# Performance work log

Measured on AMD Instinct MI355X. Metric: run time of the kernel, lower is better.

Reference implementation:

```python
"""Hybrid bidirectional encoder trunk (DEPTH layers) applied to two request groups with shared weights.

Inputs: x_prompt (BATCH, SEQ, D_MODEL), x_sample (DEC_BATCH, DEC_SEQ, D_MODEL), then the weights.
Outputs: (y_prompt (BATCH, SEQ, D_MODEL), y_sample (DEC_BATCH, DEC_SEQ, D_MODEL)).

Per layer (sandwich RMSNorm around every sub-layer):
  x += 1/2 * post(SwiGLU_1(pre(x)))
  x += post(Mixer(pre(x)))   Mixer = parallel {bidirectional RG-LRU, bidirectional S5, dilated window attention}
  x += 1/2 * post(SwiGLU_2(pre(x)))
"""
import math
import numpy as np
import jax
import jax.numpy as jnp
from jax import lax

D_MODEL = 2048
BATCH = 4
SEQ = 2048
DEPTH = 2
DEC_BATCH = 1
DEC_SEQ = 16384

LRU_WIDTH = D_MODEL // 2
LRU_BLOCKS = 16
LRU_BLOCK_W = LRU_WIDTH // LRU_BLOCKS
LRU_CONV_W = 4
LRU_C = 8.0
S5_WIDTH = D_MODEL // 2
S5_GROUP_CH = 16
S5_GROUPS = S5_WIDTH // S5_GROUP_CH
S5_STATE = 64
HEAD_DIM = 64
ATT_GROUPS = ((128, 1), (512, 4), (2048, 16))
N_ATT_GROUPS = 3
ATT_WIDTH = 3 * D_MODEL // 4
ATT_HEADS = ATT_WIDTH // HEAD_DIM
HEADS_PER_GROUP = ATT_HEADS // N_ATT_GROUPS
ATT_OUT = HEADS_PER_GROUP * HEAD_DIM
Q_BLOCK = 128
REL_BUCKETS = 32
REL_MAX_DIST = 1024
D_FF = 11 * D_MODEL // 4
N_NORMS = 6
N_IN = 2 * LRU_WIDTH + S5_WIDTH + 3 * ATT_WIDTH + 3 * D_MODEL
RMS_EPS = 1e-6
NEG_INF = -1e30


def _t5_buckets(rel):
    half = REL_BUCKETS // 2
    max_exact = half // 2
    sign = (rel > 0).astype(np.int32) * half
    n = np.abs(rel)
    large = max_exact + (np.log(np.maximum(n, 1) / max_exact)
                         / np.log(REL_MAX_DIST / max_exact) * (half - max_exact)).astype(np.int32)
    large = np.minimum(large, half - 1)
    return sign + np.where(n < max_exact, n, large)


def _rmsnorm(x, g):
    x32 = x.astype(jnp.float32)
    y = x32 * lax.rsqrt(jnp.mean(x32 * x32, axis=-1, keepdims=True) + RMS_EPS)
    return (y * g.astype(jnp.float32)).astype(x.dtype)


def _swiglu(h, w1, w3, w2):
    return (jax.nn.silu(h @ w1) * (h @ w3)) @ w2


def _centred_dwconv(x, w, b):
    T = x.shape[1]
    left = LRU_CONV_W // 2
    xp = jnp.pad(x, ((0, 0), (left, LRU_CONV_W - 1 - left), (0, 0)))
    y = b
    for kk in range(LRU_CONV_W):
        y = y + xp[:, kk:kk + T] * w[kk]
    return y


def _linear_combine(e1, e2):
    a1, b1 = e1
    a2, b2 = e2
    return a1 * a2, a2 * b1 + b2


def _complex_combine(e1, e2):
    ar1, ai1, br1, bi1 = e1
    ar2, ai2, br2, bi2 = e2
    return (ar2 * ar1 - ai2 * ai1, ar2 * ai1 + ai2 * ar1,
            ar2 * br1 - ai2 * bi1 + br2, ar2 * bi1 + ai2 * br1 + bi2)


def _rglru_direction(xc, wa, ba, wx, bx, lam, reverse):
    B, T, W = xc.shape
    xb = xc.reshape(B, T, LRU_BLOCKS, LRU_BLOCK_W)
    r = jax.nn.sigmoid(jnp.einsum('btni,nij->btnj', xb, wa).reshape(B, T, W) + ba)
    i = jax.nn.sigmoid(jnp.einsum('btni,nij->btnj', xb, wx).reshape(B, T, W) + bx)
    log_a = -LRU_C * r * jax.nn.softplus(-lam.astype(jnp.float32))
    a = jnp.exp(log_a)
    b = jnp.sqrt(-jnp.expm1(2.0 * log_a)) * (i * xc)
    _, h = lax.associative_scan(_linear_combine, (a, b), axis=1, reverse=reverse)
    return h


def _s5_direction(u, lam_re, lam_im, log_dt, b_re, b_im, c_re, c_im, reverse):
    B, T, _ = u.shape
    lr = lam_re.astype(jnp.float32)
    li = lam_im.astype(jnp.float32)
    dt = jnp.exp(log_dt.astype(jnp.float32))[:, None]
    mag = jnp.exp(lr * dt)
    ar = mag * jnp.cos(li * dt)
    ai = mag * jnp.sin(li * dt)
    den = lr * lr + li * li
    cr = ((ar - 1.0) * lr + ai * li) / den
    ci = (ai * lr - (ar - 1.0) * li) / den
    bbr = cr[..., None] * b_re - ci[..., None] * b_im
    bbi = cr[..., None] * b_im + ci[..., None] * b_re
    ug = u.reshape(B, T, S5_GROUPS, S5_GROUP_CH)
    bur = jnp.einsum('btgc,gpc->btgp', ug, bbr)
    bui = jnp.einsum('btgc,gpc->btgp', ug, bbi)
    arb = jnp.broadcast_to(ar, bur.shape)
    aib = jnp.broadcast_to(ai, bur.shape)
    _, _, xr, xi = lax.associative_scan(_complex_combine, (arb, aib, bur, bui), axis=1, reverse=reverse)
    y = jnp.einsum('btgp,gcp->btgc', xr, c_re) - jnp.einsum('btgp,gcp->btgc', xi, c_im)
    return y.reshape(B, T, S5_WIDTH)


def _dilated_attention(q, k, v, rel_bias):
    B, T, H, Dh = q.shape
    n_blk = T // Q_BLOCK
    q = q * (HEAD_DIM ** -0.5)
    specs = []
    for g, (window, dil) in enumerate(ATT_GROUPS):
        n_side = (window // 2) // dil
        offs = dil * np.arange(-n_side, n_side + 1)
        hs = slice(g * HEADS_PER_GROUP, (g + 1) * HEADS_PER_GROUP)
        bias = rel_bias[_t5_buckets(offs)][:, hs].T.astype(jnp.float32)
        specs.append((offs, bias, q[:, :, hs], k[:, :, hs], v[:, :, hs]))

    def block(i):
        pos = i * Q_BLOCK + jnp.arange(Q_BLOCK)
        outs, lses = [], []
        for offs, bias, qg, kg, vg in specs:
            idx = pos[:, None] + offs[None, :]
            valid = (idx >= 0) & (idx < T)
            idx = jnp.clip(idx, 0, T - 1)
            qb = lax.dynamic_slice_in_dim(qg, i * Q_BLOCK, Q_BLOCK, axis=1)
            kb = jnp.take(kg, idx, axis=1)
            vb = jnp.take(vg, idx, axis=1)
            s = jnp.einsum('bqhd,bqjhd->bhqj', qb, kb).astype(jnp.float32) + bias[None, :, None, :]
            s = jnp.where(valid[None, None], s, NEG_INF)
            lse = jax.nn.logsumexp(s, axis=-1)
            p = jnp.exp(s - lse[..., None])
            outs.append(jnp.einsum('bhqj,bqjhd->bqhd', p, vb.astype(jnp.float32)))
            lses.append(lse)
        wts = jnp.transpose(jax.nn.softmax(jnp.stack(lses, axis=-1), axis=-1), (0, 2, 1, 3))
        o = jnp.sum(jnp.stack(outs, axis=-1) * wts[..., None, :], axis=-1)
        return o.reshape(B, Q_BLOCK, ATT_OUT).astype(q.dtype)

    y = lax.map(block, jnp.arange(n_blk))
    return jnp.transpose(y, (1, 0, 2, 3)).reshape(B, T, ATT_OUT)


def _mixer(h, w_in, conv_w, conv_b, lru_wa, lru_ba, lru_wx, lru_bx, lru_L,
           lam_re, lam_im, log_dt, b_re, b_im, c_re, c_im, s5_d, glu_w, glu_b,
           w_br_lru, w_br_s5, w_br_att, w_out, rel_bias):
    B, T, _ = h.shape
    z = h @ w_in
    cuts = np.cumsum([LRU_WIDTH, LRU_WIDTH, S5_WIDTH, ATT_WIDTH, ATT_WIDTH, ATT_WIDTH, D_MODEL, D_MODEL])
    xl, gl, u, q, k, v, ga, gb, gc = jnp.split(z, [int(c) for c in cuts], axis=-1)
    xc = _centred_dwconv(xl, conv_w, conv_b).astype(jnp.float32)
    y_lru = (_rglru_direction(xc, lru_wa[0], lru_ba[0], lru_wx[0], lru_bx[0], lru_L[0], False)
             + _rglru_direction(xc, lru_wa[1], lru_ba[1], lru_wx[1], lru_bx[1], lru_L[1], True))
    y_lru = y_lru.astype(h.dtype) * jax.nn.gelu(gl)
    u32 = u.astype(jnp.float32)
    y = (_s5_direction(u32, lam_re[0], lam_im[0], log_dt[0], b_re[0], b_im[0], c_re[0], c_im[0], False)
         + _s5_direction(u32, lam_re[1], lam_im[1], log_dt[1], b_re[1], b_im[1], c_re[1], c_im[1], True)
         + s5_d * u32)
    y1 = jax.nn.gelu(y)
    y_s5 = (y1 * jax.nn.sigmoid(y1 @ glu_w + glu_b)).astype(h.dtype)
    y_att = _dilated_attention(q.reshape(B, T, ATT_HEADS, HEAD_DIM), k.reshape(B, T, ATT_HEADS, HEAD_DIM),
                               v.reshape(B, T, ATT_HEADS, HEAD_DIM), rel_bias)
    m = (jax.nn.sigmoid(ga) * (y_lru @ w_br_lru)
         + jax.nn.sigmoid(gb) * (y_s5 @ w_br_s5)
         + jax.nn.sigmoid(gc) * (y_att @ w_br_att))
    return m @ w_out


def _trunk(x, params):
    (norm_g, w_in, lru_conv_w, lru_conv_b, lru_wa, lru_ba, lru_wx, lru_bx, lru_L,
     s5_lam_re, s5_lam_im, s5_log_dt, s5_b_re, s5_b_im, s5_c_re, s5_c_im, s5_d, s5_glu_w, s5_glu_b,
     rel_bias, w_br_lru, w_br_s5, w_br_att, w_out, ffn_w1, ffn_w3, ffn_w2) = params
    for l in range(DEPTH):
        g = norm_g[l]
        h = _rmsnorm(x, g[0])
        x = x + 0.5 * _rmsnorm(_swiglu(h, ffn_w1[l, 0], ffn_w3[l, 0], ffn_w2[l, 0]), g[1])
        h = _rmsnorm(x, g[2])
        mix = _mixer(h, w_in[l], lru_conv_w[l], lru_conv_b[l], lru_wa[l], lru_ba[l], lru_wx[l], lru_bx[l], lru_L[l],
                     s5_lam_re[l], s5_lam_im[l], s5_log_dt[l], s5_b_re[l], s5_b_im[l], s5_c_re[l], s5_c_im[l],
                     s5_d[l], s5_glu_w[l], s5_glu_b[l], w_br_lru[l], w_br_s5[l], w_br_att[l], w_out[l], rel_bias)
        x = x + _rmsnorm(mix, g[3])
        h = _rmsnorm(x, g[4])
        x = x + 0.5 * _rmsnorm(_swiglu(h, ffn_w1[l, 1], ffn_w3[l, 1], ffn_w2[l, 1]), g[5])
    return x


def setup_inputs(seed: int = 0) -> dict:
    key = jax.random.key(seed)
    ks = jax.random.split(key, 32)
    f32 = jnp.float32
    L, D = DEPTH, D_MODEL

    def nrm(k, shape, scale):
        return jax.random.normal(k, shape, f32) * scale

    x_prompt = nrm(ks[0], (BATCH, SEQ, D), 1.0)
    x_sample = nrm(ks[1], (DEC_BATCH, DEC_SEQ, D), 1.0)
    norm_g = 1.0 + nrm(ks[2], (L, N_NORMS, D), 0.02)
    w_in = nrm(ks[3], (L, D, N_IN), D ** -0.5)
    lru_conv_w = nrm(ks[4], (L, LRU_CONV_W, LRU_WIDTH), LRU_CONV_W ** -0.5)
    lru_conv_b = nrm(ks[5], (L, LRU_WIDTH), 0.01)
    lru_wa = nrm(ks[6], (L, 2, LRU_BLOCKS, LRU_BLOCK_W, LRU_BLOCK_W), LRU_BLOCK_W ** -0.5)
    lru_ba = nrm(ks[7], (L, 2, LRU_WIDTH), 0.01)
    lru_wx = nrm(ks[8], (L, 2, LRU_BLOCKS, LRU_BLOCK_W, LRU_BLOCK_W), LRU_BLOCK_W ** -0.5)
    lru_bx = nrm(ks[9], (L, 2, LRU_WIDTH), 0.01)
    a_init = jax.random.uniform(ks[10], (L, 2, LRU_WIDTH), f32, 0.9, 0.999) ** (1.0 / LRU_C)
    lru_L = jnp.log(a_init) - jnp.log1p(-a_init)
    n_idx = jnp.arange(S5_STATE, dtype=f32)
    s5_lam_re = -0.5 + nrm(ks[11], (L, 2, S5_GROUPS, S5_STATE), 0.02)
    s5_lam_im = jnp.pi * n_idx + nrm(ks[12], (L, 2, S5_GROUPS, S5_STATE), 0.02)
    s5_log_dt = jax.random.uniform(ks[13], (L, 2, S5_GROUPS), f32, math.log(1e-3), math.log(1e-1))
    s5_b_re = nrm(ks[14], (L, 2, S5_GROUPS, S5_STATE, S5_GROUP_CH), (2 * S5_GROUP_CH) ** -0.5)
    s5_b_im = nrm(ks[15], (L, 2, S5_GROUPS, S5_STATE, S5_GROUP_CH), (2 * S5_GROUP_CH) ** -0.5)
    s5_c_re = nrm(ks[16], (L, 2, S5_GROUPS, S5_GROUP_CH, S5_STATE), 0.5)
    s5_c_im = nrm(ks[17], (L, 2, S5_GROUPS, S5_GROUP_CH, S5_STATE), 0.5)
    s5_d = nrm(ks[18], (L, S5_WIDTH), 1.0)
    s5_glu_w = nrm(ks[19], (L, S5_WIDTH, S5_WIDTH), S5_WIDTH ** -0.5)
    s5_glu_b = nrm(ks[20], (L, S5_WIDTH), 0.01)
    rel_bias = nrm(ks[21], (REL_BUCKETS, ATT_HEADS), 0.5)
    w_br_lru = nrm(ks[22], (L, LRU_WIDTH, D), LRU_WIDTH ** -0.5)
    w_br_s5 = nrm(ks[23], (L, S5_WIDTH, D), S5_WIDTH ** -0.5)
    w_br_att = nrm(ks[24], (L, ATT_OUT, D), ATT_OUT ** -0.5)
    w_out = nrm(ks[25], (L, D, D), D ** -0.5)
    ffn_w1 = nrm(ks[26], (L, 2, D, D_FF), D ** -0.5)
    ffn_w3 = nrm(ks[27], (L, 2, D, D_FF), D ** -0.5)
    ffn_w2 = nrm(ks[28], (L, 2, D_FF, D), D_FF ** -0.5)
    return {'x_prompt': x_prompt, 'x_sample': x_sample, 'norm_g': norm_g, 'w_in': w_in,
            'lru_conv_w': lru_conv_w, 'lru_conv_b': lru_conv_b, 'lru_wa': lru_wa, 'lru_ba': lru_ba,
            'lru_wx': lru_wx, 'lru_bx': lru_bx, 'lru_L': lru_L,
            's5_lam_re': s5_lam_re, 's5_lam_im': s5_lam_im, 's5_log_dt': s5_log_dt,
            's5_b_re': s5_b_re, 's5_b_im': s5_b_im, 's5_c_re': s5_c_re, 's5_c_im': s5_c_im,
            's5_d': s5_d, 's5_glu_w': s5_glu_w, 's5_glu_b': s5_glu_b, 'rel_bias': rel_bias,
            'w_br_lru': w_br_lru, 'w_br_s5': w_br_s5, 'w_br_att': w_br_att, 'w_out': w_out,
            'ffn_w1': ffn_w1, 'ffn_w3': ffn_w3, 'ffn_w2': ffn_w2}


def reference(x_prompt, x_sample, norm_g, w_in, lru_conv_w, lru_conv_b, lru_wa, lru_ba, lru_wx, lru_bx, lru_L,
              s5_lam_re, s5_lam_im, s5_log_dt, s5_b_re, s5_b_im, s5_c_re, s5_c_im, s5_d, s5_glu_w, s5_glu_b,
              rel_bias, w_br_lru, w_br_s5, w_br_att, w_out, ffn_w1, ffn_w3, ffn_w2):
    params = (norm_g, w_in, lru_conv_w, lru_conv_b, lru_wa, lru_ba, lru_wx, lru_bx, lru_L,
              s5_lam_re, s5_lam_im, s5_log_dt, s5_b_re, s5_b_im, s5_c_re, s5_c_im, s5_d, s5_glu_w, s5_glu_b,
              rel_bias, w_br_lru, w_br_s5, w_br_att, w_out, ffn_w1, ffn_w3, ffn_w2)
    y_prompt = _trunk(x_prompt, params)
    y_sample = _trunk(x_sample, params)
    return (y_prompt, y_sample)
```

## Files before the change

kernel.hip:

```cpp
#include <hip/hip_runtime.h>
#include <hip/hip_cooperative_groups.h>
#include <cstdio>
namespace cg = cooperative_groups;

#ifndef PROBE2
#define PROBE2 0
#endif
#define PREP(bit) for (int _r = 0; _r < (((PROBE2 >> (bit)) & 1) ? 2 : 1); ++_r)
#ifndef ONE_LAUNCH
#define ONE_LAUNCH 1
#endif

#define LAS __attribute__((address_space(3)))
typedef unsigned short bf16_t;
typedef short bf16x8 __attribute__((ext_vector_type(8)));
typedef float f32x4 __attribute__((ext_vector_type(4)));
typedef unsigned u32x4 __attribute__((ext_vector_type(4)));
typedef unsigned u32x2 __attribute__((ext_vector_type(2)));

constexpr int DM = 2048, MT = 24576, DFF = 5632, NSUB = MT / 16, NCHK = MT / 64;
constexpr float RMS_EPS = 1e-6f;
constexpr int LDS_BYTES = 147456;
constexpr int LDX = 2048 + 64;

constexpr size_t MiB = (size_t)1 << 20;
constexpr size_t SM_G = 0, SM_Y = 8 * MiB, SM_APOW = 24 * MiB, SM_BBAR = 26 * MiB, SM_KD = 27 * MiB, SM_LWT = 29 * MiB,
                 SM_SA = 30 * MiB, SM_SH = 33 * MiB, SM_CIN = 36 * MiB, SM_LSE = 39 * MiB, SM_RS = 41 * MiB + 512 * 1024, SM_BAR = 41 * MiB + 768 * 1024;
constexpr size_t WS_W = 42 * MiB, WS_H = 122 * MiB, WS_BIG = 222 * MiB, WS_END = 918 * MiB;
constexpr size_t B_XL = WS_BIG, B_GL = WS_BIG + 48 * MiB, B_A2 = WS_BIG + 96 * MiB, B_Q = WS_BIG + 192 * MiB, B_K = WS_BIG + 264 * MiB,
                 B_V = WS_BIG + 336 * MiB, B_GA = WS_BIG + 408 * MiB, B_GB = WS_BIG + 504 * MiB, B_GC = WS_BIG + 600 * MiB;
constexpr size_t B_HID = WS_BIG, B_Y = B_GA, B_Y1 = B_K, B_YATT = B_K + 48 * MiB, B_M = B_A2;
constexpr size_t O_S = 0, O_YS5 = 96 * MiB;
constexpr size_t W_13 = 0, W_2 = (size_t)11264 * LDX;
constexpr size_t W_IN = 0, W_GLU = (size_t)13824 * LDX, W_BRL = W_GLU + 1048576, W_BRS = W_BRL + 2097152, W_BRA = W_BRS + 2097152, W_OUT = W_BRA + 1048576;

struct Params { const float* in[29]; float* out; unsigned char* ws; int ph_lo, ph_hi; };

__device__ const unsigned char BUCKET[3][132] = {
 {11,11,11,11,11,11,11,11,11,11,11,11,11,11,11,10,10,10,10,10,10,10,10,10,10,10,10,10,10,10,10,10,10,10,10,10,10,10,9,9,9,9,9,9,9,9,9,9,9,9,8,8,8,8,8,8,8,7,6,5,4,3,2,1,0,17,18,19,20,21,22,23,24,24,24,24,24,24,24,25,25,25,25,25,25,25,25,25,25,25,25,26,26,26,26,26,26,26,26,26,26,26,26,26,26,26,26,26,26,26,26,26,26,26,27,27,27,27,27,27,27,27,27,27,27,27,27,27,27,0,0,0},
 {13,13,13,13,13,13,13,13,13,13,13,13,13,13,13,13,13,13,13,13,13,13,13,12,12,12,12,12,12,12,12,12,12,12,12,12,12,12,12,12,12,12,11,11,11,11,11,11,11,11,11,11,10,10,10,10,10,10,9,9,9,8,8,4,0,20,24,24,25,25,25,26,26,26,26,26,26,27,27,27,27,27,27,27,27,27,27,28,28,28,28,28,28,28,28,28,28,28,28,28,28,28,28,28,28,28,29,29,29,29,29,29,29,29,29,29,29,29,29,29,29,29,29,29,29,29,29,29,29,0,0,0},
 {15,15,15,15,15,15,15,15,15,15,15,15,15,15,15,15,15,15,15,15,15,15,15,15,15,15,15,15,15,15,14,14,14,14,14,14,14,14,14,14,14,14,14,14,14,13,13,13,13,13,13,13,13,13,12,12,12,12,12,11,11,10,10,9,0,25,26,26,27,27,28,28,28,28,28,29,29,29,29,29,29,29,29,29,30,30,30,30,30,30,30,30,30,30,30,30,30,30,30,31,31,31,31,31,31,31,31,31,31,31,31,31,31,31,31,31,31,31,31,31,31,31,31,31,31,31,31,31,31,0,0,0}};

__device__ __forceinline__ unsigned cvt_pk_bf16(float lo, float hi) { unsigned r; asm("v_cvt_pk_bf16_f32 %0, %1, %2" : "=v"(r) : "v"(lo), "v"(hi)); return r; }
__device__ __forceinline__ bf16_t f2bf(float f) { return (bf16_t)(cvt_pk_bf16(f, 0.f) & 0xffffu); }
__device__ __forceinline__ float bf2f(bf16_t b) { return __uint_as_float(((unsigned)b) << 16); }
__device__ __forceinline__ float bflo(unsigned w) { return __uint_as_float(w << 16); }
__device__ __forceinline__ float bfhi(unsigned w) { return __uint_as_float(w & 0xffff0000u); }
__device__ __forceinline__ float sigm(float x) { return __builtin_amdgcn_rcpf(1.0f + __expf(-x)); }
__device__ __forceinline__ float silu(float x) { return x * sigm(x); }
__device__ __forceinline__ float gelu_t(float x) { return x * sigm(1.5957691216057308f * (x + 0.044715f * x * x * x)); }
__device__ __forceinline__ float wave_sum(float v) {
#pragma unroll
    for (int o = 32; o >= 1; o >>= 1) v += __shfl_xor(v, o);
    return v;
}

__device__ __forceinline__ int ltid() { int t = threadIdx.x; asm volatile("" : "+v"(t)); return t; }
__device__ __forceinline__ int lbid() { int b = blockIdx.x; asm volatile("" : "+s"(b)); return b; }

typedef float f32x2 __attribute__((ext_vector_type(2)));
__device__ __forceinline__ f32x2 exp2_2(f32x2 v) { f32x2 r; r.x = __builtin_amdgcn_exp2f(v.x); r.y = __builtin_amdgcn_exp2f(v.y); return r; }
__device__ __forceinline__ f32x2 rcp_2(f32x2 v) { f32x2 r; r.x = __builtin_amdgcn_rcpf(v.x); r.y = __builtin_amdgcn_rcpf(v.y); return r; }
__device__ __forceinline__ f32x2 swiglu2(f32x2 a, f32x2 b, float rn, float r2) { const f32x2 q = rcp_2(exp2_2(a * rn) + 1.0f); return (a * b) * (q * r2); }
__device__ __forceinline__ f32x2 gelu2(f32x2 v) { const f32x2 z = v * ((v * v) * (-0.10294324f) + (-2.3022082f)); return v * rcp_2(exp2_2(z) + 1.0f); }
__device__ __forceinline__ f32x2 sigm2(f32x2 a, float rn) { return rcp_2(exp2_2(a * rn) + 1.0f); }

constexpr int BM = 256, BK = 64, HALF = 128, HTB = HALF * BK * 2, NXCD = 8, WGM = 4;
__device__ __forceinline__ int lds_byte(int r, int c) { const int st = (r >> 4) * 2 + (c >> 5), rr = r & 15, cc = c & 31, ob = rr * 64 + cc * 2; return st * 1024 + (ob ^ (((ob >> 9) & 1) << 5)); }
__device__ __forceinline__ void stage_rc(int b, int& R, int& C) { const int st = b / 1024, sb = b % 1024, swz = sb ^ (((sb >> 9) & 1) << 5); R = (st >> 1) * 16 + swz / 64; C = (st & 1) * 32 + (swz % 64) / 2; }
__device__ __forceinline__ int perm32(int rho) { const int n = rho >> 4, i = rho & 15; return 8 * (i >> 2) + 4 * n + (i & 3); }

struct Unit { int pm, pn, b; };
struct Gemm { const bf16_t* A; const bf16_t* Bt; int lda, ldb, K, nM, nN, nb; size_t sA, sB; };
struct Order {
    int nM, nN, nwg, tot, G, c, nb;
    __device__ void init(const Gemm& g, int G_, int c_) { nM = g.nM; nN = g.nN; nwg = nM * nN; nb = g.nb; tot = nwg * nb; G = G_; c = c_; }
    __device__ bool next(int i, Unit& u) const {
        const long L = (long)i * G + c; if (L >= tot) return false;
        if (nb > 1) { const int b = (int)(L / nwg), rem = (int)(L % nwg); u.b = b; u.pm = rem % nM; u.pn = rem / nM; return true; }
        int wgid = (int)L; { const int q = nwg / NXCD, r = nwg % NXCD, xcd = wgid % NXCD, off = wgid / NXCD; wgid = (xcd < r ? xcd * (q + 1) : r * (q + 1) + (xcd - r) * q) + off; }
        const int nig = WGM * nN, gid = wgid / nig, fm = gid * WGM, gsz = (nM - fm) < WGM ? (nM - fm) : WGM;
        u.pm = fm + ((wgid % nig) % gsz); u.pn = (wgid % nig) / gsz; u.b = 0; return true;
    }
};

__device__ __forceinline__ unsigned hw_xcc_id() { return (unsigned)__builtin_amdgcn_s_getreg((3 << 11) | 20) & 0xFu; }
template <class Epi, bool DYN = false>
__device__ __forceinline__ void gemm_phase(LAS unsigned char* lds, const Gemm g, const Epi& E, unsigned* ctr = nullptr) {
    Order S; S.init(g, (int)gridDim.x, lbid());
    const int tid = ltid(), wid = __builtin_amdgcn_readfirstlane(tid >> 6), lane = tid & 63, wr = wid >> 2, wc = wid & 3, fr = lane & 15, fq = lane >> 4;
    const int K = g.K, nt = K / BK;
    unsigned voffA[2], voffB[2];
#pragma unroll
    for (int i = 0; i < 2; ++i) { int R, C; stage_rc(tid * 16 + i * 8192, R, C); const int Rb = Epi::PERM ? ((R & ~31) + perm32(R & 31)) : R;
        voffA[i] = (unsigned)(R * g.lda + C) * 2u; voffB[i] = (unsigned)(Rb * g.ldb + C) * 2u; }
    const size_t kstep = (size_t)(BK * 2);
    const size_t hstepA = (size_t)HALF * g.lda * 2, hstepB = (size_t)HALF * g.ldb * 2;
    const size_t tstepA = 2 * hstepA, tstepB = 2 * hstepB;
    const unsigned ldsw = (unsigned)wid * 1024u;
    const int aoff = lds_byte(wr * 64 + fr, fq * 8), boff = lds_byte(wc * 32 + fr, fq * 8);
#define PG8_SA(b, h) (((b) * 2 + (h)) * HTB)
#define PG8_SB(b, h) ((4 + (b) * 2 + (h)) * HTB)
#define PG8_STAGE(bufoff, gbase, voff) do { _Pragma("unroll") for (int _i = 0; _i < 2; ++_i) \
        __builtin_amdgcn_global_load_lds((const unsigned*)((const char*)(gbase) + (voff)[_i]), (LAS unsigned*)(lds + (bufoff) + ldsw + _i * 8192), 16, 0, 0); } while (0)
#define PG8_LDA(dst, b, h) do { _Pragma("unroll") for (int m = 0; m < 4; ++m) _Pragma("unroll") for (int k = 0; k < 2; ++k) dst[m][k] = *(const LAS bf16x8*)(lds + PG8_SA(b, h) + aoff + m * 2048 + k * 1024); } while (0)
#define PG8_LDB(dst, b, h) do { _Pragma("unroll") for (int n = 0; n < 2; ++n) _Pragma("unroll") for (int k = 0; k < 2; ++k) dst[n][k] = *(const LAS bf16x8*)(lds + PG8_SB(b, h) + boff + n * 2048 + k * 1024); } while (0)
#define PG8_MMA(ai, bj, At, Bt) do { __builtin_amdgcn_s_setprio(1); _Pragma("unroll") for (int m = 0; m < 4; ++m) _Pragma("unroll") for (int n = 0; n < 2; ++n) _Pragma("unroll") for (int k = 0; k < 2; ++k) \
        acc[ai][bj][m][n] = __builtin_amdgcn_mfma_f32_16x16x32_bf16(Bt[n][k], At[m][k], acc[ai][bj][m][n], 0, 0, 0); __builtin_amdgcn_s_setprio(0); } while (0)
#define PG8_WAIT_V(n) asm volatile("s_waitcnt vmcnt(" #n ")" ::: "memory")
#define PG8_WAIT_L(n) asm volatile("s_waitcnt lgkmcnt(" #n ")" ::: "memory")
#define PG8_BAR __builtin_amdgcn_s_barrier()
#define PG8_SCHED __builtin_amdgcn_sched_barrier(0)
    Unit cur, nxt; int ui = 0;
    LAS int* slot = (LAS int*)(lds + 131072 + 64);
    const int xcd = (int)(hw_xcc_id() & 7u); int ticket = 0;
    auto rng_cnt = [&](int x) { const int q = S.nwg / NXCD, r = S.nwg % NXCD; return q + (x < r ? 1 : 0); };
    auto rng_start = [&](int x) { const int q = S.nwg / NXCD, r = S.nwg % NXCD; return x < r ? x * (q + 1) : r * (q + 1) + (x - r) * q; };
    auto decode = [&](int wgid, Unit& u) { const int nig = WGM * S.nN, gid = wgid / nig, fm = gid * WGM, gsz = (S.nM - fm) < WGM ? (S.nM - fm) : WGM; u.pm = fm + ((wgid % nig) % gsz); u.pn = (wgid % nig) / gsz; u.b = 0; };
    auto issue = [&]() { if (tid == 0) ticket = (int)__hip_atomic_fetch_add(ctr + xcd * 16, 1u, __ATOMIC_RELAXED, __HIP_MEMORY_SCOPE_AGENT); };
    auto publish = [&](int si) { if (tid == 0) { int wg = -1;
            if (ticket < rng_cnt(xcd)) wg = rng_start(xcd) + ticket;
            else { for (int k = 1; k < 8; ++k) { const int x2 = (xcd + k) & 7; const int t2 = (int)__hip_atomic_fetch_add(ctr + x2 * 16, 1u, __ATOMIC_RELAXED, __HIP_MEMORY_SCOPE_AGENT); if (t2 < rng_cnt(x2)) { wg = rng_start(x2) + t2; break; } } }
            slot[si] = wg; } };
    if (DYN) { issue(); publish(0); __syncthreads(); const int w0 = __builtin_amdgcn_readfirstlane(slot[0]); if (w0 < 0) return; decode(w0, cur); issue(); }
    else if (!S.next(0, cur)) return;
    f32x4 acc[2][2][4][2];
#pragma unroll
    for (int a = 0; a < 2; ++a)
#pragma unroll
        for (int b = 0; b < 2; ++b)
#pragma unroll
            for (int m = 0; m < 4; ++m)
#pragma unroll
                for (int n = 0; n < 2; ++n) acc[a][b][m][n] = (f32x4){0.f, 0.f, 0.f, 0.f};
    bf16x8 At[4][2], B0[2][2], B1[2][2];
    const char* cA = (const char*)(g.A + (size_t)cur.b * g.sA) + (size_t)cur.pm * tstepA; const char* cB = (const char*)(g.Bt + (size_t)cur.b * g.sB) + (size_t)cur.pn * tstepB;
    float pre[8];
    E.prefetch(pre, cur, wr, fr);
    PG8_STAGE(PG8_SB(0, 0), cB, voffB); PG8_STAGE(PG8_SA(0, 0), cA, voffA); PG8_STAGE(PG8_SB(0, 1), cB + hstepB, voffB); PG8_STAGE(PG8_SA(0, 1), cA + hstepA, voffA);
    if (wr == 1) PG8_BAR;
    PG8_WAIT_V(4); PG8_BAR;
    PG8_STAGE(PG8_SB(1, 0), cB + kstep, voffB); PG8_STAGE(PG8_SA(1, 0), cA + kstep, voffA); PG8_STAGE(PG8_SB(1, 1), cB + hstepB + kstep, voffB);
    PG8_WAIT_V(6); PG8_BAR;
    for (;;) {
        bool has_next = DYN ? false : S.next(ui + 1, nxt);
        const char* nA = has_next ? (const char*)(g.A + (size_t)nxt.b * g.sA) + (size_t)nxt.pm * tstepA : cA; const char* nB = has_next ? (const char*)(g.Bt + (size_t)nxt.b * g.sB) + (size_t)nxt.pn * tstepB : cB;
        for (int t = 0; t < nt; t += 2) {
            const bool last = (t == nt - 2);
            if (DYN && last) { const int nw = __builtin_amdgcn_readfirstlane(slot[(ui + 1) & 1]); has_next = nw >= 0;
                if (has_next) { decode(nw, nxt); nA = (const char*)g.A + (size_t)nxt.pm * tstepA; nB = (const char*)g.Bt + (size_t)nxt.pn * tstepB; } }
            const char* a1 = cA + (size_t)(t + 1) * kstep;
            const char* a2 = last ? nA : cA + (size_t)(t + 2) * kstep; const char* b2 = last ? nB : cB + (size_t)(t + 2) * kstep;
            const char* a3 = a2 + kstep; const char* b3 = b2 + kstep;
            PG8_LDB(B0, 0, 0); PG8_SCHED; PG8_LDA(At, 0, 0); PG8_STAGE(PG8_SA(1, 1), a1 + hstepA, voffA);
            PG8_WAIT_L(8); PG8_BAR; PG8_WAIT_L(0); PG8_MMA(0, 0, At, B0); PG8_BAR; PG8_SCHED;
            PG8_LDB(B1, 0, 1); PG8_STAGE(PG8_SB(0, 0), b2, voffB);
            PG8_BAR; PG8_WAIT_L(0); PG8_MMA(0, 1, At, B1); PG8_BAR;
            PG8_LDA(At, 0, 1); PG8_STAGE(PG8_SA(0, 0), a2, voffA);
            PG8_BAR; PG8_WAIT_L(0); PG8_MMA(1, 0, At, B0); PG8_BAR; PG8_SCHED;
            PG8_STAGE(PG8_SB(0, 1), b2 + hstepB, voffB);
            PG8_WAIT_V(6); PG8_BAR; PG8_MMA(1, 1, At, B1); PG8_BAR;
            PG8_LDB(B0, 1, 0); PG8_SCHED; PG8_LDA(At, 1, 0); PG8_STAGE(PG8_SA(0, 1), a2 + hstepA, voffA);
            PG8_WAIT_L(8); PG8_BAR; PG8_WAIT_L(0); PG8_MMA(0, 0, At, B0); PG8_BAR; PG8_SCHED;
            PG8_LDB(B1, 1, 1); PG8_STAGE(PG8_SB(1, 0), b3, voffB);
            PG8_BAR; PG8_WAIT_L(0); PG8_MMA(0, 1, At, B1); PG8_BAR;
            PG8_LDA(At, 1, 1); PG8_STAGE(PG8_SA(1, 0), a3, voffA);
            PG8_BAR; PG8_WAIT_L(0); PG8_MMA(1, 0, At, B0); PG8_BAR; PG8_SCHED;
            if (DYN && t == 0) publish((ui + 1) & 1);
            PG8_STAGE(PG8_SB(1, 1), b3 + hstepB, voffB);
            PG8_WAIT_V(6); PG8_BAR; PG8_MMA(1, 1, At, B1); PG8_BAR;
        }
        E(acc, cur, wr, wc, fr, fq, pre);
        if (!has_next) break;
#pragma unroll
        for (int a = 0; a < 2; ++a)
#pragma unroll
            for (int b = 0; b < 2; ++b)
#pragma unroll
                for (int m = 0; m < 4; ++m)
#pragma unroll
                    for (int n = 0; n < 2; ++n) acc[a][b][m][n] = (f32x4){0.f, 0.f, 0.f, 0.f};
        cur = nxt; cA = nA; cB = nB; ++ui;
        if (DYN) issue();
        E.prefetch(pre, cur, wr, fr);
    }
    PG8_WAIT_V(0);
    if (wr == 0) PG8_BAR;
    PG8_BAR;
#undef PG8_SA
#undef PG8_SB
#undef PG8_STAGE
#undef PG8_LDA
#undef PG8_LDB
#undef PG8_MMA
#undef PG8_WAIT_V
#undef PG8_WAIT_L
#undef PG8_BAR
#undef PG8_SCHED
}

#define GAS __attribute__((address_space(1)))
__device__ __forceinline__ u32x4 gld16(const void* p) { return *(const GAS u32x4*)(unsigned long long)p; }
__device__ __forceinline__ void gst16(void* p, u32x4 v) { *(GAS u32x4*)(unsigned long long)p = v; }
__device__ __forceinline__ void gst16nt(void* p, u32x4 v) { __builtin_nontemporal_store(v, (GAS u32x4*)(unsigned long long)p); }
typedef const f32x4 (&AccRef)[2][2][4][2];
__device__ __forceinline__ u32x4 pack8(f32x4 v0, f32x4 v1) { u32x4 w; w.x = cvt_pk_bf16(v0[0], v0[1]); w.y = cvt_pk_bf16(v0[2], v0[3]); w.z = cvt_pk_bf16(v1[0], v1[1]); w.w = cvt_pk_bf16(v1[2], v1[3]); return w; }
__device__ __forceinline__ void unpack8(u32x4 w, f32x4& v0, f32x4& v1) { v0 = (f32x4){bflo(w.x), bfhi(w.x), bflo(w.y), bfhi(w.y)}; v1 = (f32x4){bflo(w.z), bfhi(w.z), bflo(w.w), bfhi(w.w)}; }

struct EpiSwiglu {
    static constexpr bool PERM = true; bf16_t* O; const float* rs;
    __device__ __forceinline__ void prefetch(float (&pre)[8], const Unit& u, int wr, int fr) const {
#pragma unroll
        for (int i = 0; i < 8; ++i) pre[i] = rs[u.pm * BM + wr * 64 + fr + (i >> 2) * HALF + (i & 3) * 16]; }
    __device__ __forceinline__ void operator()(AccRef acc, const Unit& u, int wr, int wc, int fr, int fq, const float (&pre)[8]) const {
        const int row0 = u.pm * BM + wr * 64 + fr, col = u.pn * 128 + wc * 32 + 8 * fq;
#pragma unroll
        for (int ai = 0; ai < 2; ++ai)
#pragma unroll
            for (int m = 0; m < 4; ++m) {
                f32x4 v0, v1; const float r = pre[ai * 4 + m], rn = r * -1.4426950408889634f, r2 = r * r;
                { const f32x4 a0 = acc[ai][0][m][0], a1 = acc[ai][0][m][1], b0 = acc[ai][1][m][0], b1 = acc[ai][1][m][1];
                  const f32x2 o0 = swiglu2((f32x2){a0[0], a0[1]}, (f32x2){b0[0], b0[1]}, rn, r2), o1 = swiglu2((f32x2){a0[2], a0[3]}, (f32x2){b0[2], b0[3]}, rn, r2);
                  const f32x2 o2 = swiglu2((f32x2){a1[0], a1[1]}, (f32x2){b1[0], b1[1]}, rn, r2), o3 = swiglu2((f32x2){a1[2], a1[3]}, (f32x2){b1[2], b1[3]}, rn, r2);
                  v0 = (f32x4){o0.x, o0.y, o1.x, o1.y}; v1 = (f32x4){o2.x, o2.y, o3.x, o3.y}; }
                gst16nt(O + (size_t)(row0 + ai * HALF + m * 16) * DFF + col, pack8(v0, v1));
            }
    }
};
struct EpiBf16 {
    static constexpr bool PERM = true; bf16_t* O; int ldc;
    __device__ __forceinline__ void prefetch(float (&pre)[8], const Unit&, int, int) const {
#pragma unroll
        for (int i = 0; i < 8; ++i) pre[i] = 0.f; }
    __device__ __forceinline__ void operator()(AccRef acc, const Unit& u, int wr, int wc, int fr, int fq, const float (&pre)[8]) const {
        const int row0 = u.pm * BM + wr * 64 + fr, col0 = u.pn * BM + wc * 32 + 8 * fq;
#pragma unroll
        for (int ai = 0; ai < 2; ++ai)
#pragma unroll
            for (int m = 0; m < 4; ++m)
#pragma unroll
                for (int bj = 0; bj < 2; ++bj)
                    gst16(O + (size_t)(row0 + ai * HALF + m * 16) * ldc + col0 + bj * HALF, pack8(acc[ai][bj][m][0], acc[ai][bj][m][1]));
    }
};
struct EpiWin {
    static constexpr bool PERM = true; unsigned char* ws; const float* rs;
    __device__ __forceinline__ void prefetch(float (&pre)[8], const Unit& u, int wr, int fr) const {
#pragma unroll
        for (int i = 0; i < 8; ++i) pre[i] = rs[u.pm * BM + wr * 64 + fr + (i >> 2) * HALF + (i & 3) * 16]; }
    __device__ __forceinline__ void operator()(AccRef acc, const Unit& u, int wr, int wc, int fr, int fq, const float (&pre)[8]) const {
        const int pn = u.pn; int act, ld, cb; size_t base;
        if (pn < 4) { act = 0; ld = 1024; cb = pn * 256; base = B_XL; }
        else if (pn < 8) { act = 1; ld = 1024; cb = (pn - 4) * 256; base = B_GL; }
        else if (pn < 12) { act = 2; ld = 0; cb = (pn - 8) * 256; base = B_A2; }
        else if (pn < 18) { act = 3; ld = 1536; cb = (pn - 12) * 256; base = B_Q; }
        else if (pn < 24) { act = 0; ld = 1536; cb = (pn - 18) * 256; base = B_K; }
        else if (pn < 30) { act = 0; ld = 1536; cb = (pn - 24) * 256; base = B_V; }
        else if (pn < 38) { act = 4; ld = 2048; cb = (pn - 30) * 256; base = B_GA; }
        else if (pn < 46) { act = 4; ld = 2048; cb = (pn - 38) * 256; base = B_GB; }
        else { act = 4; ld = 2048; cb = (pn - 46) * 256; base = B_GC; }
        bf16_t* O = (bf16_t*)(ws + base);
        const int row0 = u.pm * BM + wr * 64 + fr, col0 = cb + wc * 32 + 8 * fq;
#pragma unroll
        for (int ai = 0; ai < 2; ++ai)
#pragma unroll
            for (int m = 0; m < 4; ++m)
#pragma unroll
                for (int bj = 0; bj < 2; ++bj) {
                    const int row = row0 + ai * HALF + m * 16, col = col0 + bj * HALF;
                    const float r = pre[ai * 4 + m]; f32x4 v0 = acc[ai][bj][m][0], v1 = acc[ai][bj][m][1];
                    if (act == 1) { v0 *= r; v1 *= r;
                        const f32x2 o0 = gelu2((f32x2){v0[0], v0[1]}), o1 = gelu2((f32x2){v0[2], v0[3]}), o2 = gelu2((f32x2){v1[0], v1[1]}), o3 = gelu2((f32x2){v1[2], v1[3]});
                        v0 = (f32x4){o0.x, o0.y, o1.x, o1.y}; v1 = (f32x4){o2.x, o2.y, o3.x, o3.y}; }
                    else if (act == 4) { const float rn = r * -1.4426950408889634f;
                        const f32x2 o0 = sigm2((f32x2){v0[0], v0[1]}, rn), o1 = sigm2((f32x2){v0[2], v0[3]}, rn), o2 = sigm2((f32x2){v1[0], v1[1]}, rn), o3 = sigm2((f32x2){v1[2], v1[3]}, rn);
                        v0 = (f32x4){o0.x, o0.y, o1.x, o1.y}; v1 = (f32x4){o2.x, o2.y, o3.x, o3.y}; }
                    else { const float rr = act == 3 ? r * 0.125f : r; v0 *= rr; v1 *= rr; }
                    size_t off;
                    if (act == 2) off = ((size_t)(col >> 4) * NSUB + (row >> 4)) * 512 + (row & 15) * 16 + (col & 15);
                    else off = (size_t)row * ld + col;
                    gst16nt(O + off, pack8(v0, v1));
                }
    }
};
struct EpiS {
    static constexpr bool PERM = false; float* S;
    __device__ __forceinline__ void prefetch(float (&pre)[8], const Unit&, int, int) const {
#pragma unroll
        for (int i = 0; i < 8; ++i) pre[i] = 0.f; }
    __device__ __forceinline__ void operator()(AccRef acc, const Unit& u, int wr, int wc, int fr, int fq, const float (&pre)[8]) const {
        const int row0 = u.pm * BM + wr * 64 + fr, col0 = wc * 32 + 4 * fq;
        float* base = S + (size_t)u.b * NSUB * 256;
#pragma unroll
        for (int ai = 0; ai < 2; ++ai)
#pragma unroll
            for (int m = 0; m < 4; ++m)
#pragma unroll
                for (int bj = 0; bj < 2; ++bj)
#pragma unroll
                    for (int n = 0; n < 2; ++n)
                        *(f32x4*)(base + (size_t)(row0 + ai * HALF + m * 16) * 256 + col0 + bj * HALF + n * 16) = acc[ai][bj][m][n];
    }
};
struct EpiY {
    static constexpr bool PERM = true; bf16_t* Y1;
    __device__ __forceinline__ void prefetch(float (&pre)[8], const Unit&, int, int) const {
#pragma unroll
        for (int i = 0; i < 8; ++i) pre[i] = 0.f; }
    __device__ __forceinline__ void operator()(AccRef acc, const Unit& u, int wr, int wc, int fr, int fq, const float (&pre)[8]) const {
        const int row0 = u.pm * BM + wr * 64 + fr, n0 = wc * 32 + 8 * fq;
#pragma unroll
        for (int ai = 0; ai < 2; ++ai)
#pragma unroll
            for (int m = 0; m < 4; ++m)
#pragma unroll
                for (int bj = 0; bj < 2; ++bj) {
                    const int j = row0 + ai * HALF + m * 16, nn = n0 + bj * HALF, tok = j * 16 + (nn >> 4);
                    f32x4 v0 = acc[ai][bj][m][0], v1 = acc[ai][bj][m][1];
#pragma unroll
                    for (int q = 0; q < 4; ++q) { v0[q] = gelu_t(v0[q]); v1[q] = gelu_t(v1[q]); }
                    gst16(Y1 + (size_t)tok * 1024 + u.b * 16 + (nn & 15), pack8(v0, v1));
                }
    }
};
struct EpiGlu {
    static constexpr bool PERM = true; const bf16_t* Y1; bf16_t* O; const float* bias;
    __device__ __forceinline__ void prefetch(float (&pre)[8], const Unit&, int, int) const {
#pragma unroll
        for (int i = 0; i < 8; ++i) pre[i] = 0.f; }
    __device__ __forceinline__ void operator()(AccRef acc, const Unit& u, int wr, int wc, int fr, int fq, const float (&pre)[8]) const {
        const int row0 = u.pm * BM + wr * 64 + fr, col0 = u.pn * BM + wc * 32 + 8 * fq;
        f32x4 bv[2][2];
#pragma unroll
        for (int bj = 0; bj < 2; ++bj) { bv[bj][0] = *(const GAS f32x4*)(unsigned long long)(bias + col0 + bj * HALF); bv[bj][1] = *(const GAS f32x4*)(unsigned long long)(bias + col0 + bj * HALF + 4); }
#pragma unroll
        for (int ai = 0; ai < 2; ++ai) {
            u32x4 yv[4][2];
#pragma unroll
            for (int m = 0; m < 4; ++m)
#pragma unroll
                for (int bj = 0; bj < 2; ++bj) yv[m][bj] = gld16(Y1 + (size_t)(row0 + ai * HALF + m * 16) * 1024 + col0 + bj * HALF);
#pragma unroll
            for (int m = 0; m < 4; ++m)
#pragma unroll
                for (int bj = 0; bj < 2; ++bj) {
                    f32x4 y0, y1v; unpack8(yv[m][bj], y0, y1v);
                    f32x4 v0 = acc[ai][bj][m][0] + bv[bj][0], v1 = acc[ai][bj][m][1] + bv[bj][1];
#pragma unroll
                    for (int q = 0; q < 4; ++q) { v0[q] = y0[q] * sigm(v0[q]); v1[q] = y1v[q] * sigm(v1[q]); }
                    gst16(O + (size_t)(row0 + ai * HALF + m * 16) * 1024 + col0 + bj * HALF, pack8(v0, v1));
                }
        }
    }
};
template <bool FIRST> struct EpiMerge {
    static constexpr bool PERM = true; const bf16_t* Gt; bf16_t* Mo;
    __device__ __forceinline__ void prefetch(float (&pre)[8], const Unit&, int, int) const {
#pragma unroll
        for (int i = 0; i < 8; ++i) pre[i] = 0.f; }
    __device__ __forceinline__ void operator()(AccRef acc, const Unit& u, int wr, int wc, int fr, int fq, const float (&pre)[8]) const {
        const int row0 = u.pm * BM + wr * 64 + fr, col0 = u.pn * BM + wc * 32 + 8 * fq;
#pragma unroll
        for (int ai = 0; ai < 2; ++ai) {
            u32x4 gv[4][2], mv[4][2];
#pragma unroll
            for (int m = 0; m < 4; ++m)
#pragma unroll
                for (int bj = 0; bj < 2; ++bj) { const size_t off = (size_t)(row0 + ai * HALF + m * 16) * 2048 + col0 + bj * HALF;
                    gv[m][bj] = gld16(Gt + off); mv[m][bj] = FIRST ? (u32x4){0u, 0u, 0u, 0u} : gld16(Mo + off); }
#pragma unroll
            for (int m = 0; m < 4; ++m)
#pragma unroll
                for (int bj = 0; bj < 2; ++bj) { const size_t off = (size_t)(row0 + ai * HALF + m * 16) * 2048 + col0 + bj * HALF;
                    f32x4 g0, g1; unpack8(gv[m][bj], g0, g1);
                    f32x4 v0 = g0 * acc[ai][bj][m][0], v1 = g1 * acc[ai][bj][m][1];
                    if (!FIRST) { f32x4 p0, p1; unpack8(mv[m][bj], p0, p1); v0 += p0; v1 += p1; }
                    gst16(Mo + off, pack8(v0, v1)); }
        }
    }
};

__device__ void cvt_job(unsigned char* shm, const float* src, bf16_t* dst, int K, int N, int mode, const float* kscale = nullptr, int ldd = 0) {
    if (ldd == 0) ldd = K;
    bf16_t* T = (bf16_t*)shm;
    const int tid = ltid(), bid = lbid(), nkt = K / 64, nnt = N / 256, tot = nkt * nnt;
    for (int t = bid; t < tot; t += gridDim.x) {
        const int nti = t % nnt, kt = t / nnt;
        { const int k = tid >> 3, n8 = (tid & 7) * 8;
          const float* s = src + (size_t)(kt * 64 + k) * N + nti * 256 + n8; const float ks = kscale ? kscale[kt * 64 + k] : 1.0f;
          f32x4 v[8];
#pragma unroll
          for (int q = 0; q < 4; ++q) { v[2 * q] = *(const f32x4*)(s + q * 64); v[2 * q + 1] = *(const f32x4*)(s + q * 64 + 4); }
          asm volatile("" ::: "memory");
#pragma unroll
          for (int q = 0; q < 4; ++q)
#pragma unroll
              for (int j = 0; j < 4; ++j) { T[(q * 64 + n8 + j) * 72 + k] = f2bf(v[2 * q][j] * ks); T[(q * 64 + n8 + 4 + j) * 72 + k] = f2bf(v[2 * q + 1][j] * ks); } }
        __syncthreads();
#pragma unroll
        for (int q = 0; q < 4; ++q) { const int n = q * 64 + (tid >> 3), k8 = (tid & 7) * 8; const int nn = nti * 256 + n;
          const int drow = mode == 0 ? nn : ((nn >> 7) * 256 + (nn & 127) + (mode == 2 ? 128 : 0));
          *(u32x4*)(dst + (size_t)drow * ldd + kt * 64 + k8) = *(const u32x4*)(T + n * 72 + k8); }
        __syncthreads();
    }
}
__device__ void cvt_ffn(const Params& p, unsigned char* shm, int l, int sub) {
    bf16_t* W = (bf16_t*)(p.ws + WS_W); const size_t wo = (size_t)(l * 2 + sub) * DM * DFF;
    const float* gk = p.in[2] + (l * 6 + (sub ? 4 : 0)) * DM;
    cvt_job(shm, p.in[26] + wo, W + W_13, DM, DFF, 1, gk, LDX);
    cvt_job(shm, p.in[27] + wo, W + W_13, DM, DFF, 2, gk, LDX);
    cvt_job(shm, p.in[28] + wo, W + W_2, DFF, DM, 0);
}
__device__ void cvt_mixer(const Params& p, unsigned char* shm, int l) {
    bf16_t* W = (bf16_t*)(p.ws + WS_W);
    cvt_job(shm, p.in[3] + (size_t)l * DM * 13824, W + W_IN, DM, 13824, 0, p.in[2] + (l * 6 + 2) * DM, LDX);
    cvt_job(shm, p.in[19] + (size_t)l * 1024 * 1024, W + W_GLU, 1024, 1024, 0);
    cvt_job(shm, p.in[22] + (size_t)l * 1024 * DM, W + W_BRL, 1024, DM, 0);
    cvt_job(shm, p.in[23] + (size_t)l * 1024 * DM, W + W_BRS, 1024, DM, 0);
    cvt_job(shm, p.in[24] + (size_t)l * 512 * DM, W + W_BRA, 512, DM, 0);
    cvt_job(shm, p.in[25] + (size_t)l * DM * DM, W + W_OUT, DM, DM, 0);
}

__device__ void norm_rows(const Params& p, int mode, float scale, const float* gpost) {
    const int tid = ltid(), bid = lbid(), lane = tid & 63, wid = tid >> 6;
    bf16_t* X = (bf16_t*)(p.ws + WS_H); const bf16_t* Y = (const bf16_t*)(p.ws + B_Y); float* RS = (float*)(p.ws + SM_RS);
    for (int row = bid * 8 + wid; row < MT; row += gridDim.x * 8) {
        f32x4 xv[8];
        if (mode == 0) {
            const float* xr = row < 8192 ? p.in[0] + (size_t)row * DM : p.in[1] + (size_t)(row - 8192) * DM;
#pragma unroll
            for (int c = 0; c < 4; ++c) { xv[2 * c] = *(const f32x4*)(xr + (c * 64 + lane) * 8); xv[2 * c + 1] = *(const f32x4*)(xr + (c * 64 + lane) * 8 + 4); }
            asm volatile("" ::: "memory");
        } else {
            f32x4 yv[8]; float ss = 0.f; u32x4 xw[4], yw[4]; f32x4 gq[8];
#pragma unroll
            for (int c = 0; c < 4; ++c) { xw[c] = *(const u32x4*)(X + (size_t)row * LDX + (c * 64 + lane) * 8); yw[c] = *(const u32x4*)(Y + (size_t)row * DM + (c * 64 + lane) * 8); }
#pragma unroll
            for (int c = 0; c < 4; ++c) { gq[2 * c] = *(const f32x4*)(gpost + (c * 64 + lane) * 8); gq[2 * c + 1] = *(const f32x4*)(gpost + (c * 64 + lane) * 8 + 4); }
            asm volatile("" ::: "memory");
#pragma unroll
            for (int c = 0; c < 4; ++c) { unpack8(xw[c], xv[2 * c], xv[2 * c + 1]); unpack8(yw[c], yv[2 * c], yv[2 * c + 1]); }
#pragma unroll
            for (int c = 0; c < 8; ++c) ss += yv[c][0] * yv[c][0] + yv[c][1] * yv[c][1] + yv[c][2] * yv[c][2] + yv[c][3] * yv[c][3];
            ss = wave_sum(ss);
            const float rs = rsqrtf(ss * (1.0f / DM) + RMS_EPS) * scale;
#pragma unroll
            for (int c = 0; c < 4; ++c) { xv[2 * c] += yv[2 * c] * gq[2 * c] * rs; xv[2 * c + 1] += yv[2 * c + 1] * gq[2 * c + 1] * rs; }
        }
        if (mode == 2) {
#pragma unroll
            for (int c = 0; c < 4; ++c) { *(f32x4*)(p.out + (size_t)row * DM + (c * 64 + lane) * 8) = xv[2 * c]; *(f32x4*)(p.out + (size_t)row * DM + (c * 64 + lane) * 8 + 4) = xv[2 * c + 1]; }
        } else {
            float ss = 0.f;
#pragma unroll
            for (int c = 0; c < 8; ++c) ss += xv[c][0] * xv[c][0] + xv[c][1] * xv[c][1] + xv[c][2] * xv[c][2] + xv[c][3] * xv[c][3];
            ss = wave_sum(ss);
#pragma unroll
            for (int c = 0; c < 4; ++c) *(u32x4*)(X + (size_t)row * LDX + (c * 64 + lane) * 8) = pack8(xv[2 * c], xv[2 * c + 1]);
            if (lane == 0) RS[row] = rsqrtf(ss * (1.0f / DM) + RMS_EPS);
        }
    }
}

__device__ void s5_stage1(const Params& p, int l) {
    float2* Apow = (float2*)(p.ws + SM_APOW); float2* Bbar = (float2*)(p.ws + SM_BBAR);
    for (int idx = lbid() * 512 + ltid(); idx < 8192; idx += gridDim.x * 512) {
        const float lr = p.in[11][l * 8192 + idx], li = p.in[12][l * 8192 + idx], dt = expf(p.in[13][l * 128 + (idx >> 6)]);
        f32x4 br4[4], bi4[4];
#pragma unroll
        for (int c = 0; c < 4; ++c) { br4[c] = *(const f32x4*)(p.in[14] + (size_t)l * 131072 + idx * 16 + c * 4); bi4[c] = *(const f32x4*)(p.in[15] + (size_t)l * 131072 + idx * 16 + c * 4); }
        asm volatile("" ::: "memory");
        float ar = 1.f, ai = 0.f;
        for (int k = 0; k < 18; ++k) { const float mag = expf((float)k * lr * dt); float s, c; sincosf((float)k * li * dt, &s, &c); Apow[idx * 18 + k] = make_float2(mag * c, mag * s); if (k == 1) { ar = mag * c; ai = mag * s; } }
        const float den = lr * lr + li * li, cr = ((ar - 1.0f) * lr + ai * li) / den, ci = (ai * lr - (ar - 1.0f) * li) / den;
#pragma unroll
        for (int c = 0; c < 16; ++c) { const float br = br4[c >> 2][c & 3], bi = bi4[c >> 2][c & 3];
            Bbar[idx * 16 + c] = make_float2(cr * br - ci * bi, cr * bi + ci * br); }
    }
}
__device__ void s5_stage2(const Params& p, int l) {
    const float2* Apow = (const float2*)(p.ws + SM_APOW); const float2* Bbar = (const float2*)(p.ws + SM_BBAR);
    float* Kd = (float*)(p.ws + SM_KD); bf16_t* Gm = (bf16_t*)(p.ws + SM_G); bf16_t* Ym = (bf16_t*)(p.ws + SM_Y); bf16_t* LWT = (bf16_t*)(p.ws + SM_LWT);
    const float* cre = p.in[16] + (size_t)l * 131072; const float* cim = p.in[17] + (size_t)l * 131072;
    const int gs = gridDim.x * 512, t0 = lbid() * 512 + ltid();
    for (int o = t0; o < 524288; o += gs) {
        const int c2 = o & 15, c = (o >> 4) & 15, k = (o >> 8) & 15, dg = o >> 12;
        float acc = 0.f;
        for (int p0 = 0; p0 < 64; p0 += 8) {
            float2 A[8], Bb[8]; float Cr[8], Ci[8];
#pragma unroll
            for (int q = 0; q < 8; ++q) { const int sidx = dg * 64 + p0 + q; A[q] = Apow[sidx * 18 + k]; Bb[q] = Bbar[sidx * 16 + c2]; Cr[q] = cre[(dg * 16 + c) * 64 + p0 + q]; Ci[q] = cim[(dg * 16 + c) * 64 + p0 + q]; }
            asm volatile("" ::: "memory");
#pragma unroll
            for (int q = 0; q < 8; ++q) { const float abr = A[q].x * Bb[q].x - A[q].y * Bb[q].y, abi = A[q].x * Bb[q].y + A[q].y * Bb[q].x; acc += Cr[q] * abr - Ci[q] * abi; }
        }
        Kd[o] = acc;
    }
    for (int ob = t0; ob < 64 * 65536; ob += 4 * gs) {
        float2 A1[4], B1[4], A2v[4]; float Cr[4], Ci[4];
#pragma unroll
        for (int q = 0; q < 4; ++q) { const int o = min(ob + q * gs, 64 * 65536 - 1); const int kk = o & 255, n = (o >> 8) & 255, g = o >> 16;
            { const int d = n >> 7, pp = n & 63, s = kk >> 4, c2 = kk & 15, e = d == 0 ? 15 - s : s; const int sidx = (d * 64 + g) * 64 + pp; A1[q] = Apow[sidx * 18 + e]; B1[q] = Bbar[sidx * 16 + c2]; }
            { const int tau = n >> 4, c = n & 15, d = kk >> 7, pp = kk & 63, e = d == 0 ? tau + 1 : 16 - tau; const int sidx = (d * 64 + g) * 64 + pp;
              A2v[q] = Apow[sidx * 18 + e]; Cr[q] = cre[((d * 64 + g) * 16 + c) * 64 + pp]; Ci[q] = cim[((d * 64 + g) * 16 + c) * 64 + pp]; } }
        asm volatile("" ::: "memory");
#pragma unroll
        for (int q = 0; q < 4; ++q) { const int o = ob + q * gs; if (o >= 64 * 65536) break; const int kk = o & 255, n = (o >> 8) & 255, g = o >> 16;
            Gm[o] = f2bf(((n >> 6) & 1) ? A1[q].x * B1[q].y + A1[q].y * B1[q].x : A1[q].x * B1[q].x - A1[q].y * B1[q].y);
            Ym[((size_t)g * 256 + n) * 512 + 256 + kk] = f2bf(((kk >> 6) & 1) ? -(Cr[q] * A2v[q].y + Ci[q] * A2v[q].x) : Cr[q] * A2v[q].x - Ci[q] * A2v[q].y); }
    }
    for (int o = t0; o < 262144; o += gs) {
        const int i = o & 63, j = (o >> 6) & 63, n = (o >> 12) & 15, gate = (o >> 16) & 1, d = o >> 17;
        const float* src = gate ? p.in[8] : p.in[6];
        LWT[o] = f2bf(src[(size_t)((l * 2 + d) * 16 + n) * 4096 + i * 64 + j]);
    }
}
__device__ void s5_stage3(const Params& p, int l) {
    const float* Kd = (const float*)(p.ws + SM_KD); bf16_t* Ym = (bf16_t*)(p.ws + SM_Y); const float* Dk = p.in[18] + l * 1024;
    const int gs = gridDim.x * 512;
    for (int ob = lbid() * 512 + ltid(); ob < 64 * 65536; ob += 4 * gs) {
        float kf[4], kr[4], dd[4];
#pragma unroll
        for (int q = 0; q < 4; ++q) { const int o = min(ob + q * gs, 64 * 65536 - 1); const int kk = o & 255, n = (o >> 8) & 255, g = o >> 16, s = kk >> 4, c2 = kk & 15, tau = n >> 4, c = n & 15;
            const int df = s <= tau ? tau - s : 0, dr = s >= tau ? s - tau : 0;
            kf[q] = Kd[((0 * 64 + g) * 16 + df) * 256 + c * 16 + c2]; kr[q] = Kd[((1 * 64 + g) * 16 + dr) * 256 + c * 16 + c2]; dd[q] = Dk[g * 16 + c]; }
        asm volatile("" ::: "memory");
#pragma unroll
        for (int q = 0; q < 4; ++q) { const int o = ob + q * gs; if (o >= 64 * 65536) break; const int kk = o & 255, n = (o >> 8) & 255, g = o >> 16, s = kk >> 4, c2 = kk & 15, tau = n >> 4, c = n & 15;
            float v = 0.f; if (s <= tau) v += kf[q]; if (s >= tau) v += kr[q]; if (s == tau && c == c2) v += dd[q];
            Ym[((size_t)g * 256 + n) * 512 + kk] = f2bf(v); }
    }
}
__device__ void s5_bscan(const Params& p, unsigned char* shm) {
    const float2* Apow = (const float2*)(p.ws + SM_APOW); const float* S = (const float*)((const unsigned char*)p.out + O_S); bf16_t* A2 = (bf16_t*)(p.ws + B_A2);
    float2* Es = (float2*)shm;
    const int tid = ltid();
    for (int it = lbid(); it < 192; it += gridDim.x) {
        const bool lng = it < 128;
        const int pp = tid & 63, g = lng ? it >> 1 : it - 128, d = lng ? (it & 1) : ((tid >> 6) & 1), seg = lng ? tid >> 6 : 0, seq = lng ? 4 : tid >> 7;
        const int j0 = lng ? 512 + seg * 128 : seq * 128;
        const float2 A16 = Apow[((d * 64 + g) * 64 + pp) * 18 + 16];
        const float* Sg = S + (size_t)g * NSUB * 256 + d * 128 + pp; bf16_t* Xg = A2 + (size_t)g * NSUB * 512 + 256 + d * 128 + pp;
        float xr = 0.f, xi = 0.f;
        if (lng) {
            for (int jb = 0; jb < 128; jb += 16) {
                float sr[16], si[16];
#pragma unroll
                for (int u = 0; u < 16; ++u) { const int j = d ? (j0 + 127 - (jb + u)) : (j0 + jb + u); sr[u] = Sg[(size_t)j * 256]; si[u] = Sg[(size_t)j * 256 + 64]; }
                asm volatile("" ::: "memory");
#pragma unroll
                for (int u = 0; u < 16; ++u) { const float nr = A16.x * xr - A16.y * xi + sr[u], ni = A16.x * xi + A16.y * xr + si[u]; xr = nr; xi = ni; }
            }
            Es[seg * 64 + pp] = make_float2(xr, xi);
            float2 Ab = A16;
#pragma unroll
            for (int q = 0; q < 7; ++q) Ab = make_float2(Ab.x * Ab.x - Ab.y * Ab.y, 2.0f * Ab.x * Ab.y);
            __syncthreads();
            xr = 0.f; xi = 0.f;
            for (int q = 0; q < 8; ++q) { const int sq = d ? 7 - q : q; const bool use = d ? (sq > seg) : (sq < seg);
                if (use) { const float2 E = Es[sq * 64 + pp]; const float nr = Ab.x * xr - Ab.y * xi + E.x, ni = Ab.x * xi + Ab.y * xr + E.y; xr = nr; xi = ni; } }
        }
        for (int jb = 0; jb < 128; jb += 16) {
            float sr[16], si[16];
#pragma unroll
            for (int u = 0; u < 16; ++u) { const int j = d ? (j0 + 127 - (jb + u)) : (j0 + jb + u); sr[u] = Sg[(size_t)j * 256]; si[u] = Sg[(size_t)j * 256 + 64]; }
            asm volatile("" ::: "memory");
#pragma unroll
            for (int u = 0; u < 16; ++u) { const int j = d ? (j0 + 127 - (jb + u)) : (j0 + jb + u);
                Xg[(size_t)j * 512] = f2bf(xr); Xg[(size_t)j * 512 + 64] = f2bf(xi);
                const float nr = A16.x * xr - A16.y * xi + sr[u], ni = A16.x * xi + A16.y * xr + si[u]; xr = nr; xi = ni; }
        }
        __syncthreads();
    }
}

template <int PASS>
__device__ void lru_items(const Params& p, unsigned char* shm, int l) {
    bf16_t* xraw = (bf16_t*)shm;
    float* xcf = (float*)(shm + 8704);
    bf16_t* xcb = (bf16_t*)(shm + 25344);
    bf16_t* wt = (bf16_t*)(shm + 34560);
    float* As = (float*)(shm + 71424);
    float* Bs = (float*)(shm + 104192);
    float* Pq = (float*)(shm + 136960);
    float* Hq = (float*)(shm + 139008);
    const bf16_t* XL = (const bf16_t*)(p.ws + B_XL); bf16_t* GL = (bf16_t*)(p.ws + B_GL); const bf16_t* LWT = (const bf16_t*)(p.ws + SM_LWT);
    float* SA = (float*)(p.ws + SM_SA); float* SH = (float*)(p.ws + SM_SH); const float* CIN = (const float*)(p.ws + SM_CIN);
    const float* cw = p.in[4] + l * 4096; const float* cbias = p.in[5] + l * 1024;
    const int tid = ltid(), lane = tid & 63, w = tid >> 6, fr = lane & 15, fq = lane >> 4, G_ = gridDim.x, total = NCHK * 16;
    int n_loaded = -1;
    float c0 = 0.f, c1 = 0.f, c2 = 0.f, c3 = 0.f, cb = 0.f, gba[4], gbx[4], gsp[4];
#pragma unroll
    for (int jt = 0; jt < 4; ++jt) { gba[jt] = 0.f; gbx[jt] = 0.f; gsp[jt] = 0.f; }
    u32x4 xr0 = (u32x4){0u, 0u, 0u, 0u}, xr1 = (u32x4){0u, 0u, 0u, 0u};
#define LRU_LOAD(IT) do { const int ck_ = (IT) >> 4, n_ = (IT) & 15, t0_ = ck_ * 64; const int ss_ = t0_ < 8192 ? (t0_ & ~2047) : 8192, se_ = t0_ < 8192 ? ss_ + 2048 : MT; \
        { const int row = tid >> 3, c8 = tid & 7, tok = t0_ - 2 + row; xr0 = (u32x4){0u, 0u, 0u, 0u}; if (tok >= ss_ && tok < se_) xr0 = *(const u32x4*)(XL + (size_t)tok * 1024 + n_ * 64 + c8 * 8); } \
        if (tid < 24) { const int row = 64 + (tid >> 3), c8 = tid & 7, tok = t0_ - 2 + row; xr1 = (u32x4){0u, 0u, 0u, 0u}; if (tok >= ss_ && tok < se_) xr1 = *(const u32x4*)(XL + (size_t)tok * 1024 + n_ * 64 + c8 * 8); } } while (0)
    int it = lbid();
    if (it < total) LRU_LOAD(it);
    for (; it < total; it += G_) {
        const int ck = it >> 4, n = it & 15, t0 = ck * 64;
        *(u32x4*)(xraw + (tid >> 3) * 64 + (tid & 7) * 8) = xr0;
        if (tid < 24) *(u32x4*)(xraw + (64 + (tid >> 3)) * 64 + (tid & 7) * 8) = xr1;
        if (n != n_loaded) {
            n_loaded = n;
#pragma unroll
            for (int i = 0; i < 4; ++i) { const int e = tid + 512 * i, mtx = e >> 9, rem = e & 511, j = rem >> 3, c8 = rem & 7;
                *(u32x4*)(wt + (mtx * 64 + j) * 72 + c8 * 8) = *(const u32x4*)(LWT + ((size_t)(mtx * 16 + n) * 64 + j) * 64 + c8 * 8); }
            { const int ch = n * 64 + (tid & 63); c0 = cw[ch]; c1 = cw[1024 + ch]; c2 = cw[2048 + ch]; c3 = cw[3072 + ch]; cb = cbias[ch]; }
#pragma unroll
            for (int jt = 0; jt < 4; ++jt) { const int pi = (l * 2 + (w >> 2)) * 1024 + n * 64 + jt * 16 + fr; gba[jt] = p.in[7][pi]; gbx[jt] = p.in[9][pi]; gsp[jt] = -8.0f * log1pf(__expf(-p.in[10][pi])); }
        }
        u32x4 glv = (u32x4){0u, 0u, 0u, 0u}; float cin = 0.f;
        const size_t go = (size_t)(t0 + (tid >> 3)) * 1024 + n * 64 + (tid & 7) * 8;
        const size_t so = (size_t)(ck * 2 + ((tid >> 6) & 1)) * 1024 + n * 64 + (tid & 63);
        if (PASS == 1) { glv = *(const u32x4*)(GL + go); cin = CIN[so]; }
        asm volatile("" ::: "memory");
        __syncthreads();
        if (it + G_ < total) LRU_LOAD(it + G_);
        asm volatile("" ::: "memory");
        { const int j = tid & 63;
#pragma unroll
          for (int i = 0; i < 8; ++i) { const int t = (tid >> 6) + 8 * i;
              const float v = cb + bf2f(xraw[t * 64 + j]) * c0 + bf2f(xraw[(t + 1) * 64 + j]) * c1 + bf2f(xraw[(t + 2) * 64 + j]) * c2 + bf2f(xraw[(t + 3) * 64 + j]) * c3;
              xcf[t * 65 + j] = v; xcb[t * 72 + j] = f2bf(v); } }
        __syncthreads();
        { const int d = w >> 2, tt = w & 3;
          const bf16x8 a0 = *(const bf16x8*)(xcb + (tt * 16 + fr) * 72 + fq * 8), a1 = *(const bf16x8*)(xcb + (tt * 16 + fr) * 72 + 32 + fq * 8);
#pragma unroll
          for (int jt = 0; jt < 4; ++jt) {
              f32x4 accr = (f32x4){0.f, 0.f, 0.f, 0.f}, acci = (f32x4){0.f, 0.f, 0.f, 0.f};
              const bf16_t* wr_ = wt + ((d * 2 + 0) * 64 + jt * 16 + fr) * 72 + fq * 8; const bf16_t* wi_ = wt + ((d * 2 + 1) * 64 + jt * 16 + fr) * 72 + fq * 8;
              accr = __builtin_amdgcn_mfma_f32_16x16x32_bf16(a0, *(const bf16x8*)wr_, accr, 0, 0, 0);
              accr = __builtin_amdgcn_mfma_f32_16x16x32_bf16(a1, *(const bf16x8*)(wr_ + 32), accr, 0, 0, 0);
              acci = __builtin_amdgcn_mfma_f32_16x16x32_bf16(a0, *(const bf16x8*)wi_, acci, 0, 0, 0);
              acci = __builtin_amdgcn_mfma_f32_16x16x32_bf16(a1, *(const bf16x8*)(wi_ + 32), acci, 0, 0, 0);
              const int j = jt * 16 + fr;
#pragma unroll
              for (int i = 0; i < 4; ++i) { const int t = tt * 16 + fq * 4 + i;
                  const float r = sigm(accr[i] + gba[jt]), ig = sigm(acci[i] + gbx[jt]), a = __expf(r * gsp[jt]);
                  As[(d * 64 + t) * 64 + j] = a;
                  Bs[(d * 64 + t) * 64 + j] = sqrtf(fmaxf(1.0f - a * a, 0.f)) * ig * xcf[t * 65 + j]; }
          } }
        __syncthreads();
        {
            const int seg = tid >> 7, d = (tid >> 6) & 1, j = tid & 63;
            float h = 0.f, P = 1.f;
#pragma unroll
            for (int s = 0; s < 16; ++s) { const int st = seg * 16 + s, t = d ? 63 - st : st; const float a = As[(d * 64 + t) * 64 + j]; h = a * h + Bs[(d * 64 + t) * 64 + j]; P *= a; }
            Pq[seg * 128 + (tid & 127)] = P; Hq[seg * 128 + (tid & 127)] = h;
            __syncthreads();
            if (PASS == 0) {
                if (tid < 128) { float hh = Hq[tid], PP = Pq[tid];
#pragma unroll
                    for (int q = 1; q < 4; ++q) { const float pq = Pq[q * 128 + tid]; hh = pq * hh + Hq[q * 128 + tid]; PP *= pq; }
                    SA[so] = PP; SH[so] = hh; }
            } else {
                float c = cin;
#pragma unroll
                for (int q = 0; q < 3; ++q) if (q < seg) c = Pq[q * 128 + (tid & 127)] * c + Hq[q * 128 + (tid & 127)];
#pragma unroll
                for (int s = 0; s < 16; ++s) { const int st = seg * 16 + s, t = d ? 63 - st : st; c = As[(d * 64 + t) * 64 + j] * c + Bs[(d * 64 + t) * 64 + j]; Bs[(d * 64 + t) * 64 + j] = c; }
                __syncthreads();
                const int t = tid >> 3, c8 = tid & 7;
                f32x4 g0, g1; unpack8(glv, g0, g1);
                const f32x4 f0 = *(const f32x4*)(Bs + t * 64 + c8 * 8), f1 = *(const f32x4*)(Bs + t * 64 + c8 * 8 + 4), r0 = *(const f32x4*)(Bs + (64 + t) * 64 + c8 * 8), r1 = *(const f32x4*)(Bs + (64 + t) * 64 + c8 * 8 + 4);
                *(u32x4*)(GL + go) = pack8((f0 + r0) * g0, (f1 + r1) * g1);
            }
        }
        __syncthreads();
    }
#undef LRU_LOAD
}
__device__ void lru_carry(const Params& p) {
    const float* SA = (const float*)(p.ws + SM_SA); const float* SH = (const float*)(p.ws + SM_SH); float* CIN = (float*)(p.ws + SM_CIN);
    const int tid_ = ltid();
    const int G_ = gridDim.x, b0 = lbid(), first = G_ >= 212 ? 192 : 0;
    for (int it = (b0 - first + G_) % G_; it < 20; it += G_) {
        const int c = it * 512 + tid_, ch = c & 1023, d = (c >> 10) & 1, seq = c >> 11;
        const int k0 = seq < 4 ? seq * 32 : 128, nk = seq < 4 ? 32 : 256;
        float carry = 0.f;
        for (int kb = 0; kb < nk; kb += 16) {
            float a[16], h[16];
#pragma unroll
            for (int u = 0; u < 16; ++u) { const int k = d ? (k0 + nk - 1 - (kb + u)) : (k0 + kb + u); a[u] = SA[(size_t)(k * 2 + d) * 1024 + ch]; h[u] = SH[(size_t)(k * 2 + d) * 1024 + ch]; }
            asm volatile("" ::: "memory");
#pragma unroll
            for (int u = 0; u < 16; ++u) { const int k = d ? (k0 + nk - 1 - (kb + u)) : (k0 + kb + u); CIN[(size_t)(k * 2 + d) * 1024 + ch] = carry; carry = a[u] * carry + h[u]; }
        }
    }
}

struct AttnGeom { int hd, seq_start, dil, n_lat, r, q0; };
__device__ __forceinline__ AttnGeom attn_geom(int it) {
    AttnGeom G; G.hd = it / 192; const int qt = it % 192;
    int T, lt; if (qt < 64) { G.seq_start = (qt >> 4) * 2048; T = 2048; lt = qt & 15; } else { G.seq_start = 8192; T = 16384; lt = qt - 64; }
    const int g = G.hd >> 3; G.dil = g == 0 ? 1 : (g == 1 ? 4 : 16); G.n_lat = T / G.dil; const int tpr = G.n_lat >> 7; G.r = lt / tpr; G.q0 = (lt % tpr) << 7; return G;
}
__device__ void attn_items(const Params& p, unsigned char* shm) {
    bf16_t* Ks = (bf16_t*)shm;
    bf16_t* Vt = (bf16_t*)(shm + 36864);
    bf16_t* Ps = (bf16_t*)(shm + 77824);
    float* BT = (float*)(shm + 120832);
    bf16_t* Qb = (bf16_t*)(p.ws + B_Q); const bf16_t* Kb = (const bf16_t*)(p.ws + B_K); const bf16_t* Vb = (const bf16_t*)(p.ws + B_V);
    float* LSE = (float*)(p.ws + SM_LSE);
    const int tid = ltid(), lane = tid & 63, w = tid >> 6, fr = lane & 15, fq = lane >> 4, G_ = gridDim.x;
    for (int i = tid; i < 24 * 129; i += 512) { const int hd = i / 129, j = i % 129; BT[hd * 132 + j] = p.in[21][(int)BUCKET[hd >> 3][j] * 24 + hd]; }
    u32x4 kreg[5], vreg[5]; bf16x8 q0r, q1r;
    const int total = 24 * 192;
    int it = lbid();
#define ATT_LOAD(IT) do { const AttnGeom G = attn_geom(IT); \
        _Pragma("unroll") for (int i = 0; i < 5; ++i) { const int e = tid + 512 * i, kk = e >> 3, c8 = e & 7, lat = G.q0 - 64 + kk; const bool ok = e < 2176 && kk < 256 && lat >= 0 && lat < G.n_lat; \
            kreg[i] = (u32x4){0u, 0u, 0u, 0u}; vreg[i] = (u32x4){0u, 0u, 0u, 0u}; \
            if (ok) { const size_t go = (size_t)(G.seq_start + G.r + G.dil * lat) * 1536 + G.hd * 64 + c8 * 8; kreg[i] = *(const u32x4*)(Kb + go); vreg[i] = *(const u32x4*)(Vb + go); } } \
        const size_t qo = (size_t)(G.seq_start + G.r + G.dil * (G.q0 + 16 * w + fr)) * 1536 + G.hd * 64; \
        q0r = *(const bf16x8*)(Qb + qo + fq * 8); q1r = *(const bf16x8*)(Qb + qo + 32 + fq * 8); } while (0)
    if (it < total) ATT_LOAD(it);
    for (; it < total; it += G_) {
        const AttnGeom G = attn_geom(it);
#pragma unroll
        for (int i = 0; i < 5; ++i) { const int e = tid + 512 * i, kk = e >> 3, c8 = e & 7;
            if (e < 2176) {
                if (kk < 256) *(u32x4*)(Ks + kk * 72 + c8 * 8) = kreg[i];
#pragma unroll
                for (int j = 0; j < 8; ++j) Vt[(c8 * 8 + j) * 320 + (kk ^ (c8 << 3))] = (bf16_t)((vreg[i][j >> 1] >> ((j & 1) * 16)) & 0xffffu); } }
        const bf16x8 aq0 = q0r, aq1 = q1r;
        __syncthreads();
        if (it + G_ < total) ATT_LOAD(it + G_);
        asm volatile("" ::: "memory");
        const float* bs = BT + G.hd * 132;
        f32x4 s[9];
#pragma unroll
        for (int kt = 0; kt < 9; ++kt) { const bf16_t* kr = Ks + (16 * w + 16 * kt + fr) * 72 + fq * 8;
            f32x4 a = (f32x4){0.f, 0.f, 0.f, 0.f};
            a = __builtin_amdgcn_mfma_f32_16x16x32_bf16(aq0, *(const bf16x8*)kr, a, 0, 0, 0);
            a = __builtin_amdgcn_mfma_f32_16x16x32_bf16(aq1, *(const bf16x8*)(kr + 32), a, 0, 0, 0); s[kt] = a; }
        float mx[4], ls[4];
#pragma unroll
        for (int i = 0; i < 4; ++i) { const int qi = fq * 4 + i; float m = -3.0e38f;
#pragma unroll
            for (int kt = 0; kt < 9; ++kt) { const int rel = 16 * kt + fr - 64 - qi, klat = G.q0 - 64 + 16 * w + 16 * kt + fr;
                const bool ok = rel >= -64 && rel <= 64 && klat >= 0 && klat < G.n_lat; const int bi = min(max(rel + 64, 0), 128);
                const float v = ok ? s[kt][i] + bs[bi] : -1.0e30f; s[kt][i] = v; m = fmaxf(m, v); }
            m = fmaxf(m, __shfl_xor(m, 1)); m = fmaxf(m, __shfl_xor(m, 2)); m = fmaxf(m, __shfl_xor(m, 4)); m = fmaxf(m, __shfl_xor(m, 8));
            float sum = 0.f;
#pragma unroll
            for (int kt = 0; kt < 9; ++kt) { const float pv = __expf(s[kt][i] - m); s[kt][i] = pv; sum += pv; }
            sum += __shfl_xor(sum, 1); sum += __shfl_xor(sum, 2); sum += __shfl_xor(sum, 4); sum += __shfl_xor(sum, 8);
            mx[i] = m; ls[i] = sum; }
        bf16_t* Pw = Ps + w * 16 * 168;
#pragma unroll
        for (int i = 0; i < 4; ++i) {
#pragma unroll
            for (int kt = 0; kt < 9; ++kt) Pw[(fq * 4 + i) * 168 + 16 * kt + fr] = f2bf(s[kt][i]);
            Pw[(fq * 4 + i) * 168 + 144 + fr] = 0; }
        __syncthreads();
        f32x4 o[4];
#pragma unroll
        for (int nt = 0; nt < 4; ++nt) o[nt] = (f32x4){0.f, 0.f, 0.f, 0.f};
#pragma unroll
        for (int ks = 0; ks < 5; ++ks) { const bf16x8 ap = *(const bf16x8*)(Pw + fr * 168 + ks * 32 + fq * 8);
#pragma unroll
            for (int nt = 0; nt < 4; ++nt) { const int dim = nt * 16 + fr; o[nt] = __builtin_amdgcn_mfma_f32_16x16x32_bf16(ap, *(const bf16x8*)(Vt + dim * 320 + ((16 * w + ks * 32 + fq * 8) ^ ((dim >> 3) << 3))), o[nt], 0, 0, 0); } }
        __syncthreads();
#pragma unroll
        for (int i = 0; i < 4; ++i) { const float inv = 1.0f / ls[i];
#pragma unroll
            for (int nt = 0; nt < 4; ++nt) Pw[(fq * 4 + i) * 168 + nt * 16 + fr] = f2bf(o[nt][i] * inv);
            if (fr == 0) LSE[(size_t)(G.seq_start + G.r + G.dil * (G.q0 + 16 * w + fq * 4 + i)) * 24 + G.hd] = mx[i] + __logf(ls[i]); }
        __syncthreads();
#pragma unroll
        for (int h = 0; h < 2; ++h) { const int c = lane + 64 * h, row = c >> 3, c8 = c & 7;
            *(u32x4*)(Qb + (size_t)(G.seq_start + G.r + G.dil * (G.q0 + 16 * w + row)) * 1536 + G.hd * 64 + c8 * 8) = *(const u32x4*)(Pw + row * 168 + c8 * 8); }
        __syncthreads();
    }
#undef ATT_LOAD
}
__device__ void attn_combine(const Params& p) {
    const bf16_t* Ab = (const bf16_t*)(p.ws + B_Q); const float* LSE = (const float*)(p.ws + SM_LSE); bf16_t* YA = (bf16_t*)(p.ws + B_YATT);
    for (int e = lbid() * 512 + ltid(); e < MT * 64; e += gridDim.x * 512) {
        const int tok = e >> 6, h = (e >> 3) & 7, c8 = e & 7;
        const float l0 = LSE[(size_t)tok * 24 + h], l1 = LSE[(size_t)tok * 24 + 8 + h], l2 = LSE[(size_t)tok * 24 + 16 + h];
        const float m = fmaxf(l0, fmaxf(l1, l2)); float w0 = __expf(l0 - m), w1 = __expf(l1 - m), w2 = __expf(l2 - m); const float inv = 1.0f / (w0 + w1 + w2); w0 *= inv; w1 *= inv; w2 *= inv;
        f32x4 a0, a1, b0, b1, c0, c1;
        const u32x4 ua = *(const u32x4*)(Ab + (size_t)tok * 1536 + h * 64 + c8 * 8), ub = *(const u32x4*)(Ab + (size_t)tok * 1536 + (8 + h) * 64 + c8 * 8), uc = *(const u32x4*)(Ab + (size_t)tok * 1536 + (16 + h) * 64 + c8 * 8);
        asm volatile("" ::: "memory");
        unpack8(ua, a0, a1); unpack8(ub, b0, b1); unpack8(uc, c0, c1);
        *(u32x4*)(YA + (size_t)tok * 512 + h * 64 + c8 * 8) = pack8(a0 * w0 + b0 * w1 + c0 * w2, a1 * w0 + b1 * w1 + c1 * w2);
    }
}


#define XB_TMO      128
#define XB_XCNT(j)  (256  + 64 * (j))
#define XB_XSUB(j)  (1280 + 64 * (j))
#define XB_XGEN(j)  (2304 + 64 * (j))
#define XB_TOP      3328
#define XB_TOPGEN   3392
#define XCD_BAR_WORDS 3456
#define XB_SPIN_CAP (1u << 18)
__device__ __forceinline__ unsigned xb_ld(unsigned* p)              { return __hip_atomic_load(p, __ATOMIC_RELAXED, __HIP_MEMORY_SCOPE_AGENT); }
__device__ __forceinline__ unsigned xb_add(unsigned* p, unsigned v) { return __hip_atomic_fetch_add(p, v, __ATOMIC_RELAXED, __HIP_MEMORY_SCOPE_AGENT); }
__device__ __forceinline__ unsigned xb_xcc_id() { return (unsigned)__builtin_amdgcn_s_getreg((3 << 11) | 20) & 0xFu; }
#define XB_SPIN(cond, bar) do { unsigned _sp = 0; while (cond) { __builtin_amdgcn_s_sleep(1); \
    if ((++_sp & 255u) == 0u) { if (xb_ld(&(bar)[XB_TMO])) break; if (_sp > XB_SPIN_CAP) { atomicAdd(&(bar)[XB_TMO], 1u); break; } } } } while (0)
struct XcdBarrier { unsigned* bar; unsigned x; volatile LAS unsigned* st; };
__device__ __forceinline__ XcdBarrier xcd_barrier_post(unsigned* bar, volatile LAS unsigned* st) {
    XcdBarrier b; b.bar = bar; b.x = xb_xcc_id(); b.st = st;
    if (threadIdx.x == 0) (void)xb_add(&bar[XB_XCNT(b.x)], 1u);
    return b;
}
__device__ __forceinline__ void xcd_barrier_complete(unsigned* bar, unsigned x, unsigned& nloc, unsigned& nx) {
    const unsigned G = gridDim.x * gridDim.y * gridDim.z;
    unsigned sum, cnt, mine, sp = 0u;
    for (;;) {
        sum = 0u; cnt = 0u; mine = 0u;
#pragma unroll
        for (unsigned j = 0; j < 16; ++j) { const unsigned c = xb_ld(&bar[XB_XCNT(j)]); sum += c; cnt += (c > 0u) ? 1u : 0u; mine = (j == x) ? c : mine; }
        if (sum == G) break;
        __builtin_amdgcn_s_sleep(1);
        if ((++sp & 255u) == 0u) { if (xb_ld(&bar[XB_TMO])) break; if (sp > XB_SPIN_CAP) { atomicAdd(&bar[XB_TMO], 1u); break; } }
    }
    nloc = mine > 0u ? mine : 1u; nx = cnt > 0u ? cnt : 1u;
}
__device__ __forceinline__ void xcd_barrier(const XcdBarrier& b) {
    asm volatile("s_waitcnt vmcnt(0)" ::: "memory");
    __syncthreads();
    if (threadIdx.x == 0) {
        unsigned* bar = b.bar;
        __builtin_amdgcn_s_waitcnt(0);
        unsigned nloc = b.st[0], nx = b.st[1];
        if (nloc == 0u) { xcd_barrier_complete(bar, b.x, nloc, nx); b.st[0] = nloc; b.st[1] = nx; }
        const unsigned old = xb_add(&bar[XB_XSUB(b.x)], 1u);
        const unsigned gen = old / nloc;
        if (old + 1u == (gen + 1u) * nloc) {
            __builtin_amdgcn_fence(__ATOMIC_RELEASE, "agent");
            asm volatile("s_waitcnt vmcnt(0)" ::: "memory");
            const unsigned og = xb_add(&bar[XB_TOP], 1u);
            const unsigned tg = og / nx;
            if (og + 1u == (tg + 1u) * nx) xb_add(&bar[XB_TOPGEN], 1u);
            else XB_SPIN(xb_ld(&bar[XB_TOPGEN]) == tg, bar);
            __builtin_amdgcn_fence(__ATOMIC_ACQUIRE, "agent");
            xb_add(&bar[XB_XGEN(b.x)], 1u);
            asm volatile("s_waitcnt vmcnt(0)" ::: "memory");
        } else {
            XB_SPIN(xb_ld(&bar[XB_XGEN(b.x)]) == gen, bar);
            __builtin_amdgcn_fence(__ATOMIC_ACQUIRE, "agent");
            asm volatile("s_waitcnt vmcnt(0)" ::: "memory");
        }
    }
    __syncthreads();
}

__device__ __forceinline__ Gemm mk_gemm(const bf16_t* A, int lda, const bf16_t* Bt, int ldb, int K, int nM, int nN, int nb = 1, size_t sA = 0, size_t sB = 0) {
    Gemm g; g.A = A; g.Bt = Bt; g.lda = lda; g.ldb = ldb; g.K = K; g.nM = nM; g.nN = nN; g.nb = nb; g.sA = sA; g.sB = sB; return g; }

__global__ __launch_bounds__(512, 2) void mega(Params p) {
    extern __shared__ __attribute__((aligned(16))) unsigned char shm[];
    LAS unsigned char* lds = (LAS unsigned char*)shm;
    cg::grid_group grid = cg::this_grid();
    volatile LAS unsigned* xst = (volatile LAS unsigned*)(lds + LDS_BYTES - 16);
    XcdBarrier xb; xb.bar = (unsigned*)(p.ws + SM_BAR); xb.x = 0; xb.st = xst;
    if (p.ph_hi - p.ph_lo > 1) { if (threadIdx.x == 0) { xst[0] = 0u; xst[1] = 0u; } __syncthreads(); xb = xcd_barrier_post((unsigned*)(p.ws + SM_BAR), xst); }
#pragma nounroll
    for (int ph = p.ph_lo; ph < p.ph_hi; ++ph) {
        unsigned char* ws = p.ws; asm volatile("" : "+s"(ws));
        const int l = ph == 0 ? 0 : (ph - 1) / 14, kind = ph == 0 ? 0 : (ph - 1) % 14 + 1;
        bf16_t* W = (bf16_t*)(ws + WS_W); bf16_t* H = (bf16_t*)(ws + WS_H);
        bf16_t* HID = (bf16_t*)(ws + B_HID); bf16_t* Y = (bf16_t*)(ws + B_Y); bf16_t* A2 = (bf16_t*)(ws + B_A2);
        bf16_t* Y1 = (bf16_t*)(ws + B_Y1); bf16_t* Mb = (bf16_t*)(ws + B_M);
        unsigned char* ob = (unsigned char*)p.out; asm volatile("" : "+s"(ob));
        bf16_t* YS5 = (bf16_t*)(ob + O_YS5); const float* RSp = (const float*)(ws + SM_RS);
        const float* ng = p.in[2]; const float* gl_ = ng + l * 6 * DM;
        unsigned* dynq = (unsigned*)(ws + SM_BAR) + XCD_BAR_WORDS;
#ifdef PROBE_MASK
        for (int rep = 0, reps = ((PROBE_MASK >> kind) & 1) ? 2 : 1; rep < reps; ++rep)
#endif
        switch (kind) {
        case 0:
            PREP(0) cvt_ffn(p, shm, 0, 0); s5_stage1(p, 0);
            PREP(1) norm_rows(p, 0, 0.f, nullptr);
            break;
        case 1: case 12: {
            EpiSwiglu e; e.O = HID; e.rs = RSp; gemm_phase<EpiSwiglu, true>(lds, mk_gemm(H, LDX, W + W_13, LDX, DM, MT / 256, 44), e, dynq + (l * 6 + (kind == 1 ? 0 : 4)) * 128);
        } break;
        case 2: case 13: {
            EpiBf16 e; e.O = Y; e.ldc = DM; gemm_phase<EpiBf16, true>(lds, mk_gemm(HID, DFF, W + W_2, DFF, DFF, MT / 256, 8), e, dynq + (l * 6 + (kind == 2 ? 1 : 5)) * 128);
        } break;
        case 3:
            PREP(0) cvt_mixer(p, shm, l);
            s5_stage2(p, l);
            norm_rows(p, 1, 0.5f, gl_ + 1 * DM);
            if ((PROBE2 >> 1) & 1) norm_rows(p, 1, 0.0f, gl_ + 1 * DM);
            break;
        case 4: {
            EpiWin e; e.ws = ws; e.rs = RSp; gemm_phase<EpiWin, true>(lds, mk_gemm(H, LDX, W + W_IN, LDX, DM, MT / 256, 54), e, dynq + (l * 6 + 2) * 128);
        } break;
        case 5: {
            PREP(3) { EpiS e; e.S = (float*)(ob + O_S); gemm_phase(lds, mk_gemm(A2, 512, (const bf16_t*)(ws + SM_G), 256, 256, NSUB / 256, 1, 64, (size_t)NSUB * 512, 65536), e); }
            __syncthreads();
            PREP(4) lru_items<0>(p, shm, l);
            attn_items(p, shm);
        } break;
        case 6:
            PREP(5) { lru_carry(p); s5_bscan(p, shm); attn_combine(p); }
            s5_stage3(p, l);
            break;
        case 7: {
            PREP(3) { EpiY e; e.Y1 = Y1; gemm_phase(lds, mk_gemm(A2, 512, (const bf16_t*)(ws + SM_Y), 512, 512, NSUB / 256, 1, 64, (size_t)NSUB * 512, 131072), e); }
            __syncthreads();
            lru_items<1>(p, shm, l);
        } break;
        case 8: {
            EpiGlu e; e.Y1 = Y1; e.O = YS5; e.bias = p.in[20] + l * 1024; gemm_phase(lds, mk_gemm(Y1, 1024, W + W_GLU, 1024, 1024, MT / 256, 4), e);
        } break;
        case 9: {
            { EpiMerge<true> e; e.Gt = (const bf16_t*)(ws + B_GA); e.Mo = Mb; gemm_phase(lds, mk_gemm((const bf16_t*)(ws + B_GL), 1024, W + W_BRL, 1024, 1024, MT / 256, 8), e); }
            { EpiMerge<false> e; e.Gt = (const bf16_t*)(ws + B_GB); e.Mo = Mb; gemm_phase(lds, mk_gemm(YS5, 1024, W + W_BRS, 1024, 1024, MT / 256, 8), e); }
            { EpiMerge<false> e; e.Gt = (const bf16_t*)(ws + B_GC); e.Mo = Mb; gemm_phase(lds, mk_gemm((const bf16_t*)(ws + B_YATT), 512, W + W_BRA, 512, 512, MT / 256, 8), e); }
        } break;
        case 10: {
            EpiBf16 e; e.O = Y; e.ldc = DM; gemm_phase<EpiBf16, true>(lds, mk_gemm(Mb, DM, W + W_OUT, DM, DM, MT / 256, 8), e, dynq + (l * 6 + 3) * 128);
        } break;
        case 11:
            PREP(0) cvt_ffn(p, shm, l, 1);
            norm_rows(p, 1, 1.0f, gl_ + 3 * DM);
            if ((PROBE2 >> 1) & 1) norm_rows(p, 1, 0.0f, gl_ + 3 * DM);
            break;
        default:
            if (l == 0) { PREP(0) cvt_ffn(p, shm, 1, 0); s5_stage1(p, 1); }
            norm_rows(p, l == 0 ? 1 : 2, 0.5f, gl_ + 5 * DM);
            break;
        }
        if (ph + 1 < p.ph_hi) { if (p.ph_hi > 4096) grid.sync(); else xcd_barrier(xb); }
    }
}
constexpr int N_PHASES = 1 + 2 * 14;

extern "C" void kernel_launch(void* const* d_in, const int* in_sizes, int n_in, void* d_out, int out_size, void* d_ws, size_t ws_size, hipStream_t stream) {
    static int grid = 0;
    if (grid == 0) {
        if (n_in != 29 || ws_size < WS_END) { fprintf(stderr, "kernel_launch: need 29 inputs and %zu bytes of workspace (got %d, %zu)\n", (size_t)WS_END, n_in, ws_size); grid = -1; return; }
        if (hipFuncSetAttribute((const void*)mega, hipFuncAttributeMaxDynamicSharedMemorySize, LDS_BYTES) != hipSuccess) { fprintf(stderr, "hipFuncSetAttribute failed\n"); grid = -1; return; }
        int dev = 0, cus = 0, per_cu = 0;
        (void)hipGetDevice(&dev); (void)hipDeviceGetAttribute(&cus, hipDeviceAttributeMultiprocessorCount, dev);
        (void)hipOccupancyMaxActiveBlocksPerMultiprocessor(&per_cu, (const void*)mega, 512, LDS_BYTES);
        if (per_cu < 1) per_cu = 1;
        (void)hipGetLastError();
        grid = cus * 1;
    }
    if (grid < 0) return;
    Params p{};
    for (int i = 0; i < 29; ++i) p.in[i] = (const float*)d_in[i];
    p.out = (float*)d_out; p.ws = (unsigned char*)d_ws;
    if (hipMemsetAsync((char*)d_ws + SM_BAR, 0, (XCD_BAR_WORDS + 12 * 128) * sizeof(unsigned), stream) != hipSuccess) { fprintf(stderr, "memset of the barrier / ticket words failed\n"); return; }
#if ONE_LAUNCH
    p.ph_lo = 0; p.ph_hi = N_PHASES;
    void* args[] = {&p};
    hipError_t e = hipLaunchCooperativeKernel((void*)mega, dim3(grid), dim3(512), args, LDS_BYTES, stream);
    if (e != hipSuccess) fprintf(stderr, "cooperative launch failed: %s (grid %d)\n", hipGetErrorString(e), grid);
#else
    for (int ph = 0; ph < N_PHASES; ++ph) { p.ph_lo = ph; p.ph_hi = ph + 1; hipLaunchKernelGGL(mega, dim3(grid), dim3(512), LDS_BYTES, stream, p); }
#endif
}
```

Baseline: 11.25 ms.

## Double-buffer converted weights and overlap next conversion with GEMM tail

Weight conversion to bf16 moves out of the serial norm phases. It now runs after the big GEMM phases on a second weight buffer, with tiles handed out through an atomic ticket so early-finishing blocks pick up conversion work. The aim is to fill the GEMM tail imbalance and take conversion off the critical path. The cost is a larger workspace, more ticket counters, and a thread index computed from the wave id. Unused tail_park/tail_run helpers were also added.

```diff
diff --git a/kernel.hip b/kernel.hip
--- a/kernel.hip
+++ b/kernel.hip
@@ -26,7 +26,7 @@
 constexpr size_t MiB = (size_t)1 << 20;
 constexpr size_t SM_G = 0, SM_Y = 8 * MiB, SM_APOW = 24 * MiB, SM_BBAR = 26 * MiB, SM_KD = 27 * MiB, SM_LWT = 29 * MiB,
                  SM_SA = 30 * MiB, SM_SH = 33 * MiB, SM_CIN = 36 * MiB, SM_LSE = 39 * MiB, SM_RS = 41 * MiB + 512 * 1024, SM_BAR = 41 * MiB + 768 * 1024;
-constexpr size_t WS_W = 42 * MiB, WS_H = 122 * MiB, WS_BIG = 222 * MiB, WS_END = 918 * MiB;
+constexpr size_t WS_W = 42 * MiB, WS_WSZ = 80 * MiB, WS_H = 202 * MiB, WS_BIG = 302 * MiB, WS_END = 998 * MiB;
 constexpr size_t B_XL = WS_BIG, B_GL = WS_BIG + 48 * MiB, B_A2 = WS_BIG + 96 * MiB, B_Q = WS_BIG + 192 * MiB, B_K = WS_BIG + 264 * MiB,
                  B_V = WS_BIG + 336 * MiB, B_GA = WS_BIG + 408 * MiB, B_GB = WS_BIG + 504 * MiB, B_GC = WS_BIG + 600 * MiB;
 constexpr size_t B_HID = WS_BIG, B_Y = B_GA, B_Y1 = B_K, B_YATT = B_K + 48 * MiB, B_M = B_A2;
@@ -34,7 +34,7 @@
 constexpr size_t W_13 = 0, W_2 = (size_t)11264 * LDX;
 constexpr size_t W_IN = 0, W_GLU = (size_t)13824 * LDX, W_BRL = W_GLU + 1048576, W_BRS = W_BRL + 2097152, W_BRA = W_BRS + 2097152, W_OUT = W_BRA + 1048576;
 
-struct Params { const float* in[29]; float* out; unsigned char* ws; int ph_lo, ph_hi; };
+struct Params { const float* in[29]; float* out; unsigned char* ws; int ph_lo, ph_hi; int wave, pad_; };
 
 __device__ const unsigned char BUCKET[3][132] = {
  {11,11,11,11,11,11,11,11,11,11,11,11,11,11,11,10,10,10,10,10,10,10,10,10,10,10,10,10,10,10,10,10,10,10,10,10,10,10,9,9,9,9,9,9,9,9,9,9,9,9,8,8,8,8,8,8,8,7,6,5,4,3,2,1,0,17,18,19,20,21,22,23,24,24,24,24,24,24,24,25,25,25,25,25,25,25,25,25,25,25,25,26,26,26,26,26,26,26,26,26,26,26,26,26,26,26,26,26,26,26,26,26,26,26,27,27,27,27,27,27,27,27,27,27,27,27,27,27,27,0,0,0},
@@ -55,7 +55,7 @@
     return v;
 }
 
-__device__ __forceinline__ int ltid() { int t = threadIdx.x; asm volatile("" : "+v"(t)); return t; }
+__device__ __forceinline__ int ltid(int wave) { int t = (wave << 6) | (int)__builtin_amdgcn_mbcnt_hi(~0u, __builtin_amdgcn_mbcnt_lo(~0u, 0u)); asm volatile("" : "+v"(t)); return t; }
 __device__ __forceinline__ int lbid() { int b = blockIdx.x; asm volatile("" : "+s"(b)); return b; }
 
 typedef float f32x2 __attribute__((ext_vector_type(2)));
@@ -86,9 +86,9 @@
 
 __device__ __forceinline__ unsigned hw_xcc_id() { return (unsigned)__builtin_amdgcn_s_getreg((3 << 11) | 20) & 0xFu; }
 template <class Epi, bool DYN = false>
-__device__ __forceinline__ void gemm_phase(LAS unsigned char* lds, const Gemm g, const Epi& E, unsigned* ctr = nullptr) {
+__device__ __forceinline__ void gemm_phase(LAS unsigned char* lds, const Gemm g, const Epi& E, int wave, unsigned* ctr = nullptr) {
     Order S; S.init(g, (int)gridDim.x, lbid());
-    const int tid = ltid(), wid = __builtin_amdgcn_readfirstlane(tid >> 6), lane = tid & 63, wr = wid >> 2, wc = wid & 3, fr = lane & 15, fq = lane >> 4;
+    const int tid = ltid(wave), wid = __builtin_amdgcn_readfirstlane(tid >> 6), lane = tid & 63, wr = wid >> 2, wc = wid & 3, fr = lane & 15, fq = lane >> 4;
     const int K = g.K, nt = K / BK;
     unsigned voffA[2], voffB[2];
 #pragma unroll
@@ -380,49 +380,60 @@
     }
 };
 
-__device__ void cvt_job(unsigned char* shm, const float* src, bf16_t* dst, int K, int N, int mode, const float* kscale = nullptr, int ldd = 0) {
-    if (ldd == 0) ldd = K;
+__device__ __forceinline__ void cvt_tile(unsigned char* shm, int tid, const float* src, bf16_t* dst, int K, int N, int mode, const float* kscale, int ldd, int t) {
     bf16_t* T = (bf16_t*)shm;
-    const int tid = ltid(), bid = lbid(), nkt = K / 64, nnt = N / 256, tot = nkt * nnt;
-    for (int t = bid; t < tot; t += gridDim.x) {
-        const int nti = t % nnt, kt = t / nnt;
-        { const int k = tid >> 3, n8 = (tid & 7) * 8;
-          const float* s = src + (size_t)(kt * 64 + k) * N + nti * 256 + n8; const float ks = kscale ? kscale[kt * 64 + k] : 1.0f;
-          f32x4 v[8];
-#pragma unroll
-          for (int q = 0; q < 4; ++q) { v[2 * q] = *(const f32x4*)(s + q * 64); v[2 * q + 1] = *(const f32x4*)(s + q * 64 + 4); }
-          asm volatile("" ::: "memory");
-#pragma unroll
-          for (int q = 0; q < 4; ++q)
-#pragma unroll
-              for (int j = 0; j < 4; ++j) { T[(q * 64 + n8 + j) * 72 + k] = f2bf(v[2 * q][j] * ks); T[(q * 64 + n8 + 4 + j) * 72 + k] = f2bf(v[2 * q + 1][j] * ks); } }
-        __syncthreads();
-#pragma unroll
-        for (int q = 0; q < 4; ++q) { const int n = q * 64 + (tid >> 3), k8 = (tid & 7) * 8; const int nn = nti * 256 + n;
-          const int drow = mode == 0 ? nn : ((nn >> 7) * 256 + (nn & 127) + (mode == 2 ? 128 : 0));
-          *(u32x4*)(dst + (size_t)drow * ldd + kt * 64 + k8) = *(const u32x4*)(T + n * 72 + k8); }
-        __syncthreads();
-    }
-}
-__device__ void cvt_ffn(const Params& p, unsigned char* shm, int l, int sub) {
-    bf16_t* W = (bf16_t*)(p.ws + WS_W); const size_t wo = (size_t)(l * 2 + sub) * DM * DFF;
-    const float* gk = p.in[2] + (l * 6 + (sub ? 4 : 0)) * DM;
-    cvt_job(shm, p.in[26] + wo, W + W_13, DM, DFF, 1, gk, LDX);
-    cvt_job(shm, p.in[27] + wo, W + W_13, DM, DFF, 2, gk, LDX);
-    cvt_job(shm, p.in[28] + wo, W + W_2, DFF, DM, 0);
-}
-__device__ void cvt_mixer(const Params& p, unsigned char* shm, int l) {
-    bf16_t* W = (bf16_t*)(p.ws + WS_W);
-    cvt_job(shm, p.in[3] + (size_t)l * DM * 13824, W + W_IN, DM, 13824, 0, p.in[2] + (l * 6 + 2) * DM, LDX);
-    cvt_job(shm, p.in[19] + (size_t)l * 1024 * 1024, W + W_GLU, 1024, 1024, 0);
-    cvt_job(shm, p.in[22] + (size_t)l * 1024 * DM, W + W_BRL, 1024, DM, 0);
-    cvt_job(shm, p.in[23] + (size_t)l * 1024 * DM, W + W_BRS, 1024, DM, 0);
-    cvt_job(shm, p.in[24] + (size_t)l * 512 * DM, W + W_BRA, 512, DM, 0);
-    cvt_job(shm, p.in[25] + (size_t)l * DM * DM, W + W_OUT, DM, DM, 0);
+    const int nnt = N / 256, nti = t % nnt, kt = t / nnt;
+    { const int k = tid >> 3, n8 = (tid & 7) * 8;
+      const float* s = src + (size_t)(kt * 64 + k) * N + nti * 256 + n8; const float ks = kscale ? kscale[kt * 64 + k] : 1.0f;
+      f32x4 v[8];
+#pragma unroll
+      for (int q = 0; q < 4; ++q) { v[2 * q] = *(const f32x4*)(s + q * 64); v[2 * q + 1] = *(const f32x4*)(s + q * 64 + 4); }
+      asm volatile("" ::: "memory");
+#pragma unroll
+      for (int q = 0; q < 4; ++q)
+#pragma unroll
+          for (int j = 0; j < 4; ++j) { T[(q * 64 + n8 + j) * 72 + k] = f2bf(v[2 * q][j] * ks); T[(q * 64 + n8 + 4 + j) * 72 + k] = f2bf(v[2 * q + 1][j] * ks); } }
+    __syncthreads();
+#pragma unroll
+    for (int q = 0; q < 4; ++q) { const int n = q * 64 + (tid >> 3), k8 = (tid & 7) * 8; const int nn = nti * 256 + n;
+      const int drow = mode == 0 ? nn : ((nn >> 7) * 256 + (nn & 127) + (mode == 2 ? 128 : 0));
+      *(u32x4*)(dst + (size_t)drow * ldd + kt * 64 + k8) = *(const u32x4*)(T + n * 72 + k8); }
+    __syncthreads();
+}
+__device__ __forceinline__ void cvt_ffn_tile(const Params& p, unsigned char* shm, int tid, bf16_t* W, int l, int sub, int t) {
+    const size_t wo = (size_t)(l * 2 + sub) * DM * DFF; const float* gk = p.in[2] + (l * 6 + (sub ? 4 : 0)) * DM;
+    if (t < 704) cvt_tile(shm, tid, p.in[26] + wo, W + W_13, DM, DFF, 1, gk, LDX, t);
+    else if (t < 1408) cvt_tile(shm, tid, p.in[27] + wo, W + W_13, DM, DFF, 2, gk, LDX, t - 704);
+    else cvt_tile(shm, tid, p.in[28] + wo, W + W_2, DFF, DM, 0, nullptr, DFF, t - 1408);
+}
+__device__ __forceinline__ void cvt_mixer_tile(const Params& p, unsigned char* shm, int tid, bf16_t* W, int l, int t) {
+    if (t < 1728) cvt_tile(shm, tid, p.in[3] + (size_t)l * DM * 13824, W + W_IN, DM, 13824, 0, p.in[2] + (l * 6 + 2) * DM, LDX, t);
+    else if (t < 1792) cvt_tile(shm, tid, p.in[19] + (size_t)l * 1024 * 1024, W + W_GLU, 1024, 1024, 0, nullptr, 1024, t - 1728);
+    else if (t < 1920) cvt_tile(shm, tid, p.in[22] + (size_t)l * 1024 * DM, W + W_BRL, 1024, DM, 0, nullptr, 1024, t - 1792);
+    else if (t < 2048) cvt_tile(shm, tid, p.in[23] + (size_t)l * 1024 * DM, W + W_BRS, 1024, DM, 0, nullptr, 1024, t - 1920);
+    else if (t < 2112) cvt_tile(shm, tid, p.in[24] + (size_t)l * 512 * DM, W + W_BRA, 512, DM, 0, nullptr, 512, t - 2048);
+    else cvt_tile(shm, tid, p.in[25] + (size_t)l * DM * DM, W + W_OUT, DM, DM, 0, nullptr, DM, t - 2112);
+}
+constexpr int CVT_FFN_TILES = 2112, CVT_MIXER_TILES = 2368;
+__device__ void cvt_set(const Params& p, unsigned char* shm, bf16_t* W, int l, int sub  , unsigned* ctr) {
+    const int tid = ltid(p.wave), total = sub == 1 ? CVT_MIXER_TILES : CVT_FFN_TILES;
+    volatile int* tk = (volatile int*)(shm + 131072 + 128);
+    if (ctr == nullptr) {
+        for (int t = lbid(); t < total; t += gridDim.x) { if (sub == 1) cvt_mixer_tile(p, shm, tid, W, l, t); else cvt_ffn_tile(p, shm, tid, W, l, sub == 2 ? 1 : 0, t); }
+        return;
+    }
+    for (;;) {
+        if (tid == 0) *tk = (int)__hip_atomic_fetch_add(ctr, 1u, __ATOMIC_RELAXED, __HIP_MEMORY_SCOPE_AGENT);
+        __syncthreads();
+        const int t = __builtin_amdgcn_readfirstlane(*tk);
+        __syncthreads();
+        if (t >= total) break;
+        if (sub == 1) cvt_mixer_tile(p, shm, tid, W, l, t); else cvt_ffn_tile(p, shm, tid, W, l, sub == 2 ? 1 : 0, t);
+    }
 }
 
 __device__ void norm_rows(const Params& p, int mode, float scale, const float* gpost) {
-    const int tid = ltid(), bid = lbid(), lane = tid & 63, wid = tid >> 6;
+    const int tid = ltid(p.wave), bid = lbid(), lane = tid & 63, wid = tid >> 6;
     bf16_t* X = (bf16_t*)(p.ws + WS_H); const bf16_t* Y = (const bf16_t*)(p.ws + B_Y); float* RS = (float*)(p.ws + SM_RS);
     for (int row = bid * 8 + wid; row < MT; row += gridDim.x * 8) {
         f32x4 xv[8];
@@ -464,7 +475,7 @@
 
 __device__ void s5_stage1(const Params& p, int l) {
     float2* Apow = (float2*)(p.ws + SM_APOW); float2* Bbar = (float2*)(p.ws + SM_BBAR);
-    for (int idx = lbid() * 512 + ltid(); idx < 8192; idx += gridDim.x * 512) {
+    for (int idx = lbid() * 512 + ltid(p.wave); idx < 8192; idx += gridDim.x * 512) {
         const float lr = p.in[11][l * 8192 + idx], li = p.in[12][l * 8192 + idx], dt = expf(p.in[13][l * 128 + (idx >> 6)]);
         f32x4 br4[4], bi4[4];
 #pragma unroll
@@ -482,7 +493,7 @@
     const float2* Apow = (const float2*)(p.ws + SM_APOW); const float2* Bbar = (const float2*)(p.ws + SM_BBAR);
     float* Kd = (float*)(p.ws + SM_KD); bf16_t* Gm = (bf16_t*)(p.ws + SM_G); bf16_t* Ym = (bf16_t*)(p.ws + SM_Y); bf16_t* LWT = (bf16_t*)(p.ws + SM_LWT);
     const float* cre = p.in[16] + (size_t)l * 131072; const float* cim = p.in[17] + (size_t)l * 131072;
-    const int gs = gridDim.x * 512, t0 = lbid() * 512 + ltid();
+    const int gs = gridDim.x * 512, t0 = lbid() * 512 + ltid(p.wave);
     for (int o = t0; o < 524288; o += gs) {
         const int c2 = o & 15, c = (o >> 4) & 15, k = (o >> 8) & 15, dg = o >> 12;
         float acc = 0.f;
@@ -518,7 +529,7 @@
 __device__ void s5_stage3(const Params& p, int l) {
     const float* Kd = (const float*)(p.ws + SM_KD); bf16_t* Ym = (bf16_t*)(p.ws + SM_Y); const float* Dk = p.in[18] + l * 1024;
     const int gs = gridDim.x * 512;
-    for (int ob = lbid() * 512 + ltid(); ob < 64 * 65536; ob += 4 * gs) {
+    for (int ob = lbid() * 512 + ltid(p.wave); ob < 64 * 65536; ob += 4 * gs) {
         float kf[4], kr[4], dd[4];
 #pragma unroll
         for (int q = 0; q < 4; ++q) { const int o = min(ob + q * gs, 64 * 65536 - 1); const int kk = o & 255, n = (o >> 8) & 255, g = o >> 16, s = kk >> 4, c2 = kk & 15, tau = n >> 4, c = n & 15;
@@ -534,7 +545,7 @@
 __device__ void s5_bscan(const Params& p, unsigned char* shm) {
     const float2* Apow = (const float2*)(p.ws + SM_APOW); const float* S = (const float*)((const unsigned char*)p.out + O_S); bf16_t* A2 = (bf16_t*)(p.ws + B_A2);
     float2* Es = (float2*)shm;
-    const int tid = ltid();
+    const int tid = ltid(p.wave);
     for (int it = lbid(); it < 192; it += gridDim.x) {
         const bool lng = it < 128;
         const int pp = tid & 63, g = lng ? it >> 1 : it - 128, d = lng ? (it & 1) : ((tid >> 6) & 1), seg = lng ? tid >> 6 : 0, seq = lng ? 4 : tid >> 7;
@@ -587,7 +598,7 @@
     const bf16_t* XL = (const bf16_t*)(p.ws + B_XL); bf16_t* GL = (bf16_t*)(p.ws + B_GL); const bf16_t* LWT = (const bf16_t*)(p.ws + SM_LWT);
     float* SA = (float*)(p.ws + SM_SA); float* SH = (float*)(p.ws + SM_SH); const float* CIN = (const float*)(p.ws + SM_CIN);
     const float* cw = p.in[4] + l * 4096; const float* cbias = p.in[5] + l * 1024;
-    const int tid = ltid(), lane = tid & 63, w = tid >> 6, fr = lane & 15, fq = lane >> 4, G_ = gridDim.x, total = NCHK * 16;
+    const int tid = ltid(p.wave), lane = tid & 63, w = tid >> 6, fr = lane & 15, fq = lane >> 4, G_ = gridDim.x, total = NCHK * 16;
     int n_loaded = -1;
     float c0 = 0.f, c1 = 0.f, c2 = 0.f, c3 = 0.f, cb = 0.f, gba[4], gbx[4], gsp[4];
 #pragma unroll
@@ -674,7 +685,7 @@
 }
 __device__ void lru_carry(const Params& p) {
     const float* SA = (const float*)(p.ws + SM_SA); const float* SH = (const float*)(p.ws + SM_SH); float* CIN = (float*)(p.ws + SM_CIN);
-    const int tid_ = ltid();
+    const int tid_ = ltid(p.wave);
     const int G_ = gridDim.x, b0 = lbid(), first = G_ >= 212 ? 192 : 0;
     for (int it = (b0 - first + G_) % G_; it < 20; it += G_) {
         const int c = it * 512 + tid_, ch = c & 1023, d = (c >> 10) & 1, seq = c >> 11;
@@ -704,7 +715,7 @@
     float* BT = (float*)(shm + 120832);
     bf16_t* Qb = (bf16_t*)(p.ws + B_Q); const bf16_t* Kb = (const bf16_t*)(p.ws + B_K); const bf16_t* Vb = (const bf16_t*)(p.ws + B_V);
     float* LSE = (float*)(p.ws + SM_LSE);
-    const int tid = ltid(), lane = tid & 63, w = tid >> 6, fr = lane & 15, fq = lane >> 4, G_ = gridDim.x;
+    const int tid = ltid(p.wave), lane = tid & 63, w = tid >> 6, fr = lane & 15, fq = lane >> 4, G_ = gridDim.x;
     for (int i = tid; i < 24 * 129; i += 512) { const int hd = i / 129, j = i % 129; BT[hd * 132 + j] = p.in[21][(int)BUCKET[hd >> 3][j] * 24 + hd]; }
     u32x4 kreg[5], vreg[5]; bf16x8 q0r, q1r;
     const int total = 24 * 192;
@@ -778,7 +789,7 @@
 }
 __device__ void attn_combine(const Params& p) {
     const bf16_t* Ab = (const bf16_t*)(p.ws + B_Q); const float* LSE = (const float*)(p.ws + SM_LSE); bf16_t* YA = (bf16_t*)(p.ws + B_YATT);
-    for (int e = lbid() * 512 + ltid(); e < MT * 64; e += gridDim.x * 512) {
+    for (int e = lbid() * 512 + ltid(p.wave); e < MT * 64; e += gridDim.x * 512) {
         const int tok = e >> 6, h = (e >> 3) & 7, c8 = e & 7;
         const float l0 = LSE[(size_t)tok * 24 + h], l1 = LSE[(size_t)tok * 24 + 8 + h], l2 = LSE[(size_t)tok * 24 + 16 + h];
         const float m = fmaxf(l0, fmaxf(l1, l2)); float w0 = __expf(l0 - m), w1 = __expf(l1 - m), w2 = __expf(l2 - m); const float inv = 1.0f / (w0 + w1 + w2); w0 *= inv; w1 *= inv; w2 *= inv;
@@ -805,9 +816,9 @@
 #define XB_SPIN(cond, bar) do { unsigned _sp = 0; while (cond) { __builtin_amdgcn_s_sleep(1); \
     if ((++_sp & 255u) == 0u) { if (xb_ld(&(bar)[XB_TMO])) break; if (_sp > XB_SPIN_CAP) { atomicAdd(&(bar)[XB_TMO], 1u); break; } } } } while (0)
 struct XcdBarrier { unsigned* bar; unsigned x; volatile LAS unsigned* st; };
-__device__ __forceinline__ XcdBarrier xcd_barrier_post(unsigned* bar, volatile LAS unsigned* st) {
+__device__ __forceinline__ XcdBarrier xcd_barrier_post(unsigned* bar, volatile LAS unsigned* st, int wave) {
     XcdBarrier b; b.bar = bar; b.x = xb_xcc_id(); b.st = st;
-    if (threadIdx.x == 0) (void)xb_add(&bar[XB_XCNT(b.x)], 1u);
+    if (ltid(wave) == 0) (void)xb_add(&bar[XB_XCNT(b.x)], 1u);
     return b;
 }
 __device__ __forceinline__ void xcd_barrier_complete(unsigned* bar, unsigned x, unsigned& nloc, unsigned& nx) {
@@ -823,10 +834,10 @@
     }
     nloc = mine > 0u ? mine : 1u; nx = cnt > 0u ? cnt : 1u;
 }
-__device__ __forceinline__ void xcd_barrier(const XcdBarrier& b) {
+__device__ __forceinline__ void xcd_barrier(const XcdBarrier& b, int wave) {
     asm volatile("s_waitcnt vmcnt(0)" ::: "memory");
     __syncthreads();
-    if (threadIdx.x == 0) {
+    if (ltid(wave) == 0) {
         unsigned* bar = b.bar;
         __builtin_amdgcn_s_waitcnt(0);
         unsigned nloc = b.st[0], nx = b.st[1];
@@ -855,18 +866,34 @@
 __device__ __forceinline__ Gemm mk_gemm(const bf16_t* A, int lda, const bf16_t* Bt, int ldb, int K, int nM, int nN, int nb = 1, size_t sA = 0, size_t sB = 0) {
     Gemm g; g.A = A; g.Bt = Bt; g.lda = lda; g.ldb = ldb; g.K = K; g.nM = nM; g.nN = nN; g.nb = nb; g.sA = sA; g.sB = sB; return g; }
 
-__global__ __launch_bounds__(512, 2) void mega(Params p) {
+__device__ __forceinline__ void tail_park(unsigned char* shm, int tid, const void* wnext, const void* ctr, int code) {
+    volatile unsigned* st = (volatile unsigned*)(shm + 131072 + 192);
+    if (tid == 0) { const unsigned long long a = (unsigned long long)wnext, b = (unsigned long long)ctr;
+        st[0] = (unsigned)a; st[1] = (unsigned)(a >> 32); st[2] = (unsigned)b; st[3] = (unsigned)(b >> 32); st[4] = (unsigned)code; }
+}
+__device__ __forceinline__ void tail_run(const Params& p, unsigned char* shm) {
+    volatile unsigned* st = (volatile unsigned*)(shm + 131072 + 192);
+    __syncthreads();
+    const unsigned a0 = __builtin_amdgcn_readfirstlane(st[0]), a1 = __builtin_amdgcn_readfirstlane(st[1]), b0 = __builtin_amdgcn_readfirstlane(st[2]), b1 = __builtin_amdgcn_readfirstlane(st[3]);
+    const int code = __builtin_amdgcn_readfirstlane(st[4]);
+    bf16_t* Wn = (bf16_t*)(((unsigned long long)a1 << 32) | a0); unsigned* ctr = (unsigned*)(((unsigned long long)b1 << 32) | b0);
+    if (code & 256) cvt_set(p, shm, Wn, (code >> 4) & 15, code & 15, ctr);
+}
+__global__ __launch_bounds__(512, 2) void mega(Params p0) {
+    Params p = p0; p.wave = __builtin_amdgcn_readfirstlane((int)(threadIdx.x >> 6));
     extern __shared__ __attribute__((aligned(16))) unsigned char shm[];
     LAS unsigned char* lds = (LAS unsigned char*)shm;
     cg::grid_group grid = cg::this_grid();
     volatile LAS unsigned* xst = (volatile LAS unsigned*)(lds + LDS_BYTES - 16);
     XcdBarrier xb; xb.bar = (unsigned*)(p.ws + SM_BAR); xb.x = 0; xb.st = xst;
-    if (p.ph_hi - p.ph_lo > 1) { if (threadIdx.x == 0) { xst[0] = 0u; xst[1] = 0u; } __syncthreads(); xb = xcd_barrier_post((unsigned*)(p.ws + SM_BAR), xst); }
+    if (p.ph_hi - p.ph_lo > 1) { if (ltid(p.wave) == 0) { xst[0] = 0u; xst[1] = 0u; } __syncthreads(); xb = xcd_barrier_post((unsigned*)(p.ws + SM_BAR), xst, p.wave); }
 #pragma nounroll
     for (int ph = p.ph_lo; ph < p.ph_hi; ++ph) {
         unsigned char* ws = p.ws; asm volatile("" : "+s"(ws));
         const int l = ph == 0 ? 0 : (ph - 1) / 14, kind = ph == 0 ? 0 : (ph - 1) % 14 + 1;
-        bf16_t* W = (bf16_t*)(ws + WS_W); bf16_t* H = (bf16_t*)(ws + WS_H);
+        const int wsub = kind <= 2 ? 0 : (kind >= 12 ? 2 : 1);
+        bf16_t* W = (bf16_t*)(ws + WS_W + (size_t)((l * 3 + wsub) & 1) * WS_WSZ);
+        bf16_t* H = (bf16_t*)(ws + WS_H);
         bf16_t* HID = (bf16_t*)(ws + B_HID); bf16_t* Y = (bf16_t*)(ws + B_Y); bf16_t* A2 = (bf16_t*)(ws + B_A2);
         bf16_t* Y1 = (bf16_t*)(ws + B_Y1); bf16_t* Mb = (bf16_t*)(ws + B_M);
         unsigned char* ob = (unsigned char*)p.out; asm volatile("" : "+s"(ob));
@@ -878,26 +905,33 @@
 #endif
         switch (kind) {
         case 0:
-            PREP(0) cvt_ffn(p, shm, 0, 0); s5_stage1(p, 0);
+            cvt_set(p, shm, W, 0, 0, nullptr); s5_stage1(p, 0);
             PREP(1) norm_rows(p, 0, 0.f, nullptr);
             break;
         case 1: case 12: {
-            EpiSwiglu e; e.O = HID; e.rs = RSp; gemm_phase<EpiSwiglu, true>(lds, mk_gemm(H, LDX, W + W_13, LDX, DM, MT / 256, 44), e, dynq + (l * 6 + (kind == 1 ? 0 : 4)) * 128);
+            EpiSwiglu e; e.O = HID; e.rs = RSp; gemm_phase<EpiSwiglu, true>(lds, mk_gemm(H, LDX, W + W_13, LDX, DM, MT / 256, 44), e, p.wave, dynq + (l * 6 + (kind == 1 ? 0 : 4)) * 128);
+            __syncthreads();
+            { const int l2 = ph >= 15 ? 1 : 0, k2 = ph - 14 * l2, ws2 = k2 == 1 ? 0 : 2;
+              bf16_t* Wn = (bf16_t*)(p.ws + WS_W + (size_t)((l2 * 3 + ws2 + 1) & 1) * WS_WSZ); unsigned* ctr = (unsigned*)(p.ws + SM_BAR) + XCD_BAR_WORDS + 12 * 128 + (l2 * 3 + ws2) * 16;
+              if (k2 == 1) cvt_set(p, shm, Wn, l2, 1, ctr); else if (l2 == 0) cvt_set(p, shm, Wn, 1, 0, ctr); }
         } break;
         case 2: case 13: {
-            EpiBf16 e; e.O = Y; e.ldc = DM; gemm_phase<EpiBf16, true>(lds, mk_gemm(HID, DFF, W + W_2, DFF, DFF, MT / 256, 8), e, dynq + (l * 6 + (kind == 2 ? 1 : 5)) * 128);
+            EpiBf16 e; e.O = Y; e.ldc = DM; gemm_phase<EpiBf16, true>(lds, mk_gemm(HID, DFF, W + W_2, DFF, DFF, MT / 256, 8), e, p.wave, dynq + (l * 6 + (kind == 2 ? 1 : 5)) * 128);
         } break;
         case 3:
-            PREP(0) cvt_mixer(p, shm, l);
             s5_stage2(p, l);
             norm_rows(p, 1, 0.5f, gl_ + 1 * DM);
             if ((PROBE2 >> 1) & 1) norm_rows(p, 1, 0.0f, gl_ + 1 * DM);
             break;
         case 4: {
-            EpiWin e; e.ws = ws; e.rs = RSp; gemm_phase<EpiWin, true>(lds, mk_gemm(H, LDX, W + W_IN, LDX, DM, MT / 256, 54), e, dynq + (l * 6 + 2) * 128);
+            EpiWin e; e.ws = ws; e.rs = RSp; gemm_phase<EpiWin, true>(lds, mk_gemm(H, LDX, W + W_IN, LDX, DM, MT / 256, 54), e, p.wave, dynq + (l * 6 + 2) * 128);
+            __syncthreads();
+            { const int l2 = ph >= 15 ? 1 : 0;
+              bf16_t* Wn = (bf16_t*)(p.ws + WS_W + (size_t)((l2 * 3 + 2) & 1) * WS_WSZ); unsigned* ctr = (unsigned*)(p.ws + SM_BAR) + XCD_BAR_WORDS + 12 * 128 + (l2 * 3 + 1) * 16;
+              cvt_set(p, shm, Wn, l2, 2, ctr); }
         } break;
         case 5: {
-            PREP(3) { EpiS e; e.S = (float*)(ob + O_S); gemm_phase(lds, mk_gemm(A2, 512, (const bf16_t*)(ws + SM_G), 256, 256, NSUB / 256, 1, 64, (size_t)NSUB * 512, 65536), e); }
+            PREP(3) { EpiS e; e.S = (float*)(ob + O_S); gemm_phase(lds, mk_gemm(A2, 512, (const bf16_t*)(ws + SM_G), 256, 256, NSUB / 256, 1, 64, (size_t)NSUB * 512, 65536), e, p.wave); }
             __syncthreads();
             PREP(4) lru_items<0>(p, shm, l);
             attn_items(p, shm);
@@ -907,32 +941,31 @@
             s5_stage3(p, l);
             break;
         case 7: {
-            PREP(3) { EpiY e; e.Y1 = Y1; gemm_phase(lds, mk_gemm(A2, 512, (const bf16_t*)(ws + SM_Y), 512, 512, NSUB / 256, 1, 64, (size_t)NSUB * 512, 131072), e); }
+            PREP(3) { EpiY e; e.Y1 = Y1; gemm_phase(lds, mk_gemm(A2, 512, (const bf16_t*)(ws + SM_Y), 512, 512, NSUB / 256, 1, 64, (size_t)NSUB * 512, 131072), e, p.wave); }
             __syncthreads();
             lru_items<1>(p, shm, l);
         } break;
         case 8: {
-            EpiGlu e; e.Y1 = Y1; e.O = YS5; e.bias = p.in[20] + l * 1024; gemm_phase(lds, mk_gemm(Y1, 1024, W + W_GLU, 1024, 1024, MT / 256, 4), e);
+            EpiGlu e; e.Y1 = Y1; e.O = YS5; e.bias = p.in[20] + l * 1024; gemm_phase(lds, mk_gemm(Y1, 1024, W + W_GLU, 1024, 1024, MT / 256, 4), e, p.wave);
         } break;
         case 9: {
-            { EpiMerge<true> e; e.Gt = (const bf16_t*)(ws + B_GA); e.Mo = Mb; gemm_phase(lds, mk_gemm((const bf16_t*)(ws + B_GL), 1024, W + W_BRL, 1024, 1024, MT / 256, 8), e); }
-            { EpiMerge<false> e; e.Gt = (const bf16_t*)(ws + B_GB); e.Mo = Mb; gemm_phase(lds, mk_gemm(YS5, 1024, W + W_BRS, 1024, 1024, MT / 256, 8), e); }
-            { EpiMerge<false> e; e.Gt = (const bf16_t*)(ws + B_GC); e.Mo = Mb; gemm_phase(lds, mk_gemm((const bf16_t*)(ws + B_YATT), 512, W + W_BRA, 512, 512, MT / 256, 8), e); }
+            { EpiMerge<true> e; e.Gt = (const bf16_t*)(ws + B_GA); e.Mo = Mb; gemm_phase(lds, mk_gemm((const bf16_t*)(ws + B_GL), 1024, W + W_BRL, 1024, 1024, MT / 256, 8), e, p.wave); }
+            { EpiMerge<false> e; e.Gt = (const bf16_t*)(ws + B_GB); e.Mo = Mb; gemm_phase(lds, mk_gemm(YS5, 1024, W + W_BRS, 1024, 1024, MT / 256, 8), e, p.wave); }
+            { EpiMerge<false> e; e.Gt = (const bf16_t*)(ws + B_GC); e.Mo = Mb; gemm_phase(lds, mk_gemm((const bf16_t*)(ws + B_YATT), 512, W + W_BRA, 512, 512, MT / 256, 8), e, p.wave); }
         } break;
         case 10: {
-            EpiBf16 e; e.O = Y; e.ldc = DM; gemm_phase<EpiBf16, true>(lds, mk_gemm(Mb, DM, W + W_OUT, DM, DM, MT / 256, 8), e, dynq + (l * 6 + 3) * 128);
+            EpiBf16 e; e.O = Y; e.ldc = DM; gemm_phase<EpiBf16, true>(lds, mk_gemm(Mb, DM, W + W_OUT, DM, DM, MT / 256, 8), e, p.wave, dynq + (l * 6 + 3) * 128);
         } break;
         case 11:
-            PREP(0) cvt_ffn(p, shm, l, 1);
             norm_rows(p, 1, 1.0f, gl_ + 3 * DM);
             if ((PROBE2 >> 1) & 1) norm_rows(p, 1, 0.0f, gl_ + 3 * DM);
             break;
         default:
-            if (l == 0) { PREP(0) cvt_ffn(p, shm, 1, 0); s5_stage1(p, 1); }
+            if (l == 0) s5_stage1(p, 1);
             norm_rows(p, l == 0 ? 1 : 2, 0.5f, gl_ + 5 * DM);
             break;
         }
-        if (ph + 1 < p.ph_hi) { if (p.ph_hi > 4096) grid.sync(); else xcd_barrier(xb); }
+        if (ph + 1 < p.ph_hi) { if (p.ph_hi > 4096) grid.sync(); else xcd_barrier(xb, p.wave); }
     }
 }
 constexpr int N_PHASES = 1 + 2 * 14;
@@ -953,7 +986,7 @@
     Params p{};
     for (int i = 0; i < 29; ++i) p.in[i] = (const float*)d_in[i];
     p.out = (float*)d_out; p.ws = (unsigned char*)d_ws;
-    if (hipMemsetAsync((char*)d_ws + SM_BAR, 0, (XCD_BAR_WORDS + 12 * 128) * sizeof(unsigned), stream) != hipSuccess) { fprintf(stderr, "memset of the barrier / ticket words failed\n"); return; }
+    if (hipMemsetAsync((char*)d_ws + SM_BAR, 0, (XCD_BAR_WORDS + 13 * 128) * sizeof(unsigned), stream) != hipSuccess) { fprintf(stderr, "memset of the barrier / ticket words failed\n"); return; }
 #if ONE_LAUNCH
     p.ph_lo = 0; p.ph_hi = N_PHASES;
     void* args[] = {&p};
```

Result: no change. 11.06 ms (-1.7%).
